# Kernel optimization log

Measured on AMD Instinct MI355X. Metric: run time of the kernel, lower is better.

Reference implementation:

```python
"""Hybrid bidirectional encoder trunk: DEPTH layers of parallel head groups (Hymba-style).

Each layer:
  x <- x + gate1(c) * W_out[ concat( ConformerConv(h), ShortGatedConv(h), DiffAttention(h) ) ],
       h = adaLN(RMSNorm(x); c), with all three groups read from one combined input projection h @ W_in
  x <- x + gate2(c) * SwiGLU(adaLN(RMSNorm(x); c))

Inputs:  x (BATCH, SEQ, D_MODEL) float32, c (BATCH, D_MODEL) float32, positions (SEQ,) int32,
         plus per-layer parameters stacked on a leading DEPTH axis.
Output:  (BATCH, SEQ, D_MODEL).
"""
import jax, jax.numpy as jnp
from jax import lax
import numpy as np

D_MODEL = 1024
BATCH = 32
SEQ = 2048
DEPTH = 4

CONF_WIDTH = D_MODEL // 4
CONF_KERNEL = 31
SC_WIDTH = D_MODEL // 4
SC_KERNEL = 3
ATTN_WIDTH = D_MODEL // 2
ATTN_HEADS = 4
V_HEAD_DIM = ATTN_WIDTH // ATTN_HEADS
QK_HEAD_DIM = V_HEAD_DIM // 2
D_MIX = CONF_WIDTH + SC_WIDTH + ATTN_WIDTH
QK_WIDTH = ATTN_HEADS * 2 * QK_HEAD_DIM
IN_WIDTH = 2 * CONF_WIDTH + 3 * SC_WIDTH + 2 * QK_WIDTH + ATTN_WIDTH
D_FF = -(-8 * D_MODEL // (3 * 256)) * 256
ROPE_THETA = 10000.0
Q_BLOCK = 128
EPS = 1e-6


def rms_norm(x, g):
    xf = x.astype(jnp.float32)
    y = xf * lax.rsqrt(jnp.mean(xf * xf, axis=-1, keepdims=True) + EPS)
    return (y * g.astype(jnp.float32)).astype(x.dtype)


def modulate(h, shift, scale):
    return h * (1.0 + scale[:, None, :]) + shift[:, None, :]


def depthwise_conv(u, w, b=None):
    k = w.shape[0]
    out = lax.conv_general_dilated(
        u, w[:, None, :].astype(u.dtype), window_strides=(1,),
        padding=[(k // 2, k // 2)], dimension_numbers=("NWC", "WIO", "NWC"),
        feature_group_count=u.shape[-1])
    if b is not None:
        out = out + b.astype(out.dtype)
    return out


def rope_tables(positions):
    inv_freq = ROPE_THETA ** (-jnp.arange(0, QK_HEAD_DIM, 2, dtype=jnp.float32) / QK_HEAD_DIM)
    ang = positions.astype(jnp.float32)[:, None] * inv_freq[None, :]
    ang = jnp.concatenate([ang, ang], axis=-1)
    return jnp.cos(ang), jnp.sin(ang)


def apply_rope(t, cos, sin):
    half = QK_HEAD_DIM // 2
    rot = jnp.concatenate([-t[..., half:], t[..., :half]], axis=-1)
    return t * cos[None, :, None, None, :] + rot * sin[None, :, None, None, :]


def conformer_conv(za, conv_w, conv_b, norm_g):
    val, gate = jnp.split(za, 2, axis=-1)
    u = val * jax.nn.sigmoid(gate)
    u = depthwise_conv(u, conv_w, conv_b)
    return jax.nn.silu(rms_norm(u, norm_g))


def short_gated_conv(zb, conv_w, norm_g):
    bg, cg, hv = jnp.split(zb, 3, axis=-1)
    y = bg * depthwise_conv(cg * hv, conv_w)
    return rms_norm(y, norm_g)


def diff_attention(zq, zk, zv, cos, sin, q_g, k_g, lq1, lk1, lq2, lk2, out_g, lambda_init):
    bsz, seq = zq.shape[0], zq.shape[1]
    q = zq.reshape(bsz, seq, ATTN_HEADS, 2, QK_HEAD_DIM)
    k = zk.reshape(bsz, seq, ATTN_HEADS, 2, QK_HEAD_DIM)
    v = zv.reshape(bsz, seq, ATTN_HEADS, V_HEAD_DIM)
    q = apply_rope(rms_norm(q, q_g), cos, sin) * (QK_HEAD_DIM ** -0.5)
    k = apply_rope(rms_norm(k, k_g), cos, sin)
    lam = (jnp.exp(jnp.sum(lq1.astype(jnp.float32) * lk1.astype(jnp.float32)))
           - jnp.exp(jnp.sum(lq2.astype(jnp.float32) * lk2.astype(jnp.float32)))
           + lambda_init)
    n_blk = seq // Q_BLOCK
    q_blocks = jnp.moveaxis(q.reshape(bsz, n_blk, Q_BLOCK, ATTN_HEADS, 2, QK_HEAD_DIM), 1, 0)

    def block(qb):
        s = jnp.einsum("bqhcd,bkhcd->bhcqk", qb, k).astype(jnp.float32)
        p = jax.nn.softmax(s, axis=-1)
        w = p[:, :, 0] - lam * p[:, :, 1]
        return jnp.einsum("bhqk,bkhe->bqhe", w, v.astype(jnp.float32))

    o = lax.map(block, q_blocks)
    o = jnp.moveaxis(o, 0, 1).reshape(bsz, seq, ATTN_HEADS, V_HEAD_DIM).astype(zv.dtype)
    o = rms_norm(o, out_g) * (1.0 - lambda_init)
    return o.reshape(bsz, seq, ATTN_WIDTH)


def swiglu(h, w_gate_up, w_down):
    g, u = jnp.split(h @ w_gate_up, 2, axis=-1)
    return (jax.nn.silu(g) * u) @ w_down


def setup_inputs(seed: int = 0) -> dict:
    key = jax.random.key(seed)
    ks = jax.random.split(key, 24)
    f32 = jnp.float32
    nrm = lambda k, shape, s: jax.random.normal(k, shape, f32) * s
    gain = lambda k, shape: 1.0 + 0.02 * jax.random.normal(k, shape, f32)
    L, D = DEPTH, D_MODEL
    return {
        "x": nrm(ks[0], (BATCH, SEQ, D), 1.0),
        "c": nrm(ks[1], (BATCH, D), 1.0),
        "positions": jnp.arange(SEQ, dtype=jnp.int32),
        "norm1_g": gain(ks[2], (L, D)),
        "norm2_g": gain(ks[3], (L, D)),
        "w_ada": nrm(ks[4], (L, D, 6 * D), D ** -0.5),
        "b_ada": nrm(ks[5], (L, 6 * D), 0.02),
        "w_in": nrm(ks[6], (L, D, IN_WIDTH), D ** -0.5),
        "conv_a_w": nrm(ks[7], (L, CONF_KERNEL, CONF_WIDTH), CONF_KERNEL ** -0.5),
        "conv_a_b": nrm(ks[8], (L, CONF_WIDTH), 0.02),
        "conv_a_norm_g": gain(ks[9], (L, CONF_WIDTH)),
        "conv_b_w": nrm(ks[10], (L, SC_KERNEL, SC_WIDTH), SC_KERNEL ** -0.5),
        "sc_norm_g": gain(ks[11], (L, SC_WIDTH)),
        "q_norm_g": gain(ks[12], (L, QK_HEAD_DIM)),
        "k_norm_g": gain(ks[13], (L, QK_HEAD_DIM)),
        "lam_q1": nrm(ks[14], (L, QK_HEAD_DIM), 0.1),
        "lam_k1": nrm(ks[15], (L, QK_HEAD_DIM), 0.1),
        "lam_q2": nrm(ks[16], (L, QK_HEAD_DIM), 0.1),
        "lam_k2": nrm(ks[17], (L, QK_HEAD_DIM), 0.1),
        "attn_norm_g": gain(ks[18], (L, V_HEAD_DIM)),
        "w_out": nrm(ks[19], (L, D_MIX, D), D_MIX ** -0.5),
        "w_gate_up": nrm(ks[20], (L, D, 2 * D_FF), D ** -0.5),
        "w_down": nrm(ks[21], (L, D_FF, D), D_FF ** -0.5),
    }


def reference(x, c, positions, norm1_g, norm2_g, w_ada, b_ada, w_in, conv_a_w, conv_a_b,
              conv_a_norm_g, conv_b_w, sc_norm_g, q_norm_g, k_norm_g, lam_q1, lam_k1,
              lam_q2, lam_k2, attn_norm_g, w_out, w_gate_up, w_down):
    cos, sin = rope_tables(positions)
    c_act = jax.nn.silu(c)
    split_idx = np.cumsum([2 * CONF_WIDTH, 3 * SC_WIDTH, QK_WIDTH, QK_WIDTH])
    for l in range(DEPTH):
        lambda_init = 0.8 - 0.6 * float(np.exp(-0.3 * l))
        mod = c_act @ w_ada[l] + b_ada[l]
        sh1, sc1, g1, sh2, sc2, g2 = jnp.split(mod, 6, axis=-1)

        h = modulate(rms_norm(x, norm1_g[l]), sh1, sc1)
        z = h @ w_in[l]
        za, zb, zq, zk, zv = jnp.split(z, split_idx, axis=-1)
        ya = conformer_conv(za, conv_a_w[l], conv_a_b[l], conv_a_norm_g[l])
        yb = short_gated_conv(zb, conv_b_w[l], sc_norm_g[l])
        yc = diff_attention(zq, zk, zv, cos, sin, q_norm_g[l], k_norm_g[l], lam_q1[l], lam_k1[l],
                            lam_q2[l], lam_k2[l], attn_norm_g[l], lambda_init)
        mix = jnp.concatenate([ya, yb, yc], axis=-1) @ w_out[l]
        x = x + g1[:, None, :] * mix

        h = modulate(rms_norm(x, norm2_g[l]), sh2, sc2)
        x = x + g2[:, None, :] * swiglu(h, w_gate_up[l], w_down[l])
    return x
```

## Files before the change

kernel.hip:

```cpp
#include <hip/hip_runtime.h>
#include <hip/hip_cooperative_groups.h>
#include <cstdio>
namespace cg = cooperative_groups;

#ifndef MK_MULTI
#define MK_MULTI 0
#endif

#define LAS __attribute__((address_space(3)))
#define DI __device__ __forceinline__
typedef unsigned short bf16_t;
typedef short bf16x8 __attribute__((ext_vector_type(8)));
typedef float f32x4 __attribute__((ext_vector_type(4)));
typedef float f32x2 __attribute__((ext_vector_type(2)));
typedef float f32x16 __attribute__((ext_vector_type(16)));
typedef unsigned u32x4 __attribute__((ext_vector_type(4)));
typedef unsigned u32x2 __attribute__((ext_vector_type(2)));
typedef __bf16 bf16x2n __attribute__((ext_vector_type(2)));

constexpr int NB = 32, SEQ = 2048, DM = 1024, MTOK = NB * SEQ, NL = 4, INW = 2816, DFF = 2816, GU = 2 * DFF;
constexpr int MODW = 6 * DM;
constexpr float EPS = 1e-6f;
constexpr float LOG2E = 1.4426950408889634f;
constexpr int LDS_BYTES = 131072 + 16;
constexpr int NPHASE = 1 + 8 * NL;

constexpr size_t WS_WT_IN = 0;
constexpr size_t WS_WT_OUT = WS_WT_IN + (size_t)NL * INW * DM * 2;
constexpr size_t WS_WT_GU = WS_WT_OUT + (size_t)NL * DM * DM * 2;
constexpr size_t WS_WT_DN = WS_WT_GU + (size_t)NL * GU * DM * 2;
constexpr size_t WS_MOD = WS_WT_DN + (size_t)NL * DM * DFF * 2;
constexpr size_t WS_ROPE = WS_MOD + (size_t)NL * NB * MODW * 4;
constexpr size_t WS_H = WS_ROPE + (size_t)2 * SEQ * 32 * 4;
constexpr size_t WS_Z = WS_H + (size_t)MTOK * DM * 2;
constexpr size_t WS_QH = WS_Z + (size_t)MTOK * INW * 2;
constexpr size_t WS_KH = WS_QH + (size_t)MTOK * 512 * 2;
constexpr size_t WS_MIX = WS_KH + (size_t)MTOK * 512 * 2;
constexpr size_t WS_BAR = WS_MIX + (size_t)MTOK * DM * 2;
constexpr size_t WS_END = WS_BAR + 16384;

struct Params {
    const float* x; const float* c; const int* pos;
    const float *norm1_g, *norm2_g, *w_ada, *b_ada, *w_in, *conv_a_w, *conv_a_b, *conv_a_norm_g, *conv_b_w, *sc_norm_g,
        *q_norm_g, *k_norm_g, *lam_q1, *lam_k1, *lam_q2, *lam_k2, *attn_norm_g, *w_out, *w_gate_up, *w_down;
    float* out; unsigned char* ws;
    int ph_lo, ph_hi;
};

DI unsigned pk2(float lo, float hi) { f32x2 v = {lo, hi}; return __builtin_bit_cast(unsigned, __builtin_convertvector(v, bf16x2n)); }
DI float bf_lo(unsigned u) { return __uint_as_float(u << 16); }
DI float bf_hi(unsigned u) { return __uint_as_float(u & 0xffff0000u); }
DI float wave_sum(float v) {
#pragma unroll
    for (int o = 1; o < 64; o <<= 1) v += __shfl_xor(v, o);
    return v;
}
DI float wave_max(float v) {
#pragma unroll
    for (int o = 1; o < 64; o <<= 1) v = fmaxf(v, __shfl_xor(v, o));
    return v;
}
DI int opq(int v) { asm volatile("" : "+v"(v)); return v; }
DI float sigmoidf_fast(float v) { return __builtin_amdgcn_rcpf(1.0f + __builtin_amdgcn_exp2f(-v * LOG2E)); }

namespace pg8 {
constexpr int BM = 256, BK = 64, HALF = 128, HTB = HALF * BK * 2, NXCD = 8, WGM = 8;
DI int lds_byte(int r, int c) { const int st = (r >> 4) * 2 + (c >> 5), rr = r & 15, cc = c & 31, ob = rr * 64 + cc * 2; return st * 1024 + (ob ^ (((ob >> 9) & 1) << 5)); }
DI void stage_rc(int b, int& R, int& C) { const int st = b / 1024, sb = b % 1024, swz = sb ^ (((sb >> 9) & 1) << 5); R = (st >> 1) * 16 + swz / 64; C = (st & 1) * 32 + (swz % 64) / 2; }
DI int perm32(int rho) { const int n = rho >> 4, i = rho & 15; return 8 * (i >> 2) + 4 * n + (i & 3); }
struct Unit { int pm, pn; };
struct Gemm { const bf16_t* A; const bf16_t* Bt; int M, N, K; };
struct StaticOrder {
    int nM, nN, nwg, G, c;
    DI void init(int M, int N, int G_, int c_) { nM = M / BM; nN = N / BM; nwg = nM * nN; G = G_; c = c_; }
    DI bool next(int i, Unit& u) const {
        const long L = (long)i * G + c; if (L >= nwg) return false;
        int wgid = (int)L; { const int q = nwg / NXCD, r = nwg % NXCD, xcd = wgid % NXCD, off = wgid / NXCD; wgid = (xcd < r ? xcd * (q + 1) : r * (q + 1) + (xcd - r) * q) + off; }
        const int nig = WGM * nN, gid = wgid / nig, fm = gid * WGM, gsz = (nM - fm) < WGM ? (nM - fm) : WGM;
        u.pm = fm + ((wgid % nig) % gsz); u.pn = (wgid % nig) / gsz; return true;
    }
};

struct EpiZ {
    static constexpr bool PERM = true;
    bf16_t* O; int ldc;
    DI void operator()(const f32x4 (&acc)[2][2][4][2], const Unit& u, int wr, int wc, int fr, int fq) const {
        const int row0 = u.pm * BM + wr * 64 + fr, col0 = u.pn * BM + wc * 32 + 8 * fq;
#pragma unroll
        for (int ai = 0; ai < 2; ++ai)
#pragma unroll
            for (int m = 0; m < 4; ++m) { bf16_t* rowp = O + (size_t)(row0 + ai * HALF + m * 16) * ldc + col0;
#pragma unroll
                for (int bj = 0; bj < 2; ++bj) { const f32x4 v0 = acc[ai][bj][m][0], v1 = acc[ai][bj][m][1];
                    u32x4 w; w.x = pk2(v0[0], v0[1]); w.y = pk2(v0[2], v0[3]); w.z = pk2(v1[0], v1[1]); w.w = pk2(v1[2], v1[3]);
                    *(u32x4*)(rowp + bj * HALF) = w; } }
    }
};
struct EpiRes {
    static constexpr bool PERM = false;
    const float* xin; float* xout; const float* gate;
    DI void operator()(const f32x4 (&acc)[2][2][4][2], const Unit& u, int wr, int wc, int fr, int fq) const {
        const int row0 = u.pm * BM + wr * 64 + fr, col0 = u.pn * BM + wc * 32 + 4 * fq, b = (u.pm * BM) / SEQ;
        f32x4 gv[2][2];
#pragma unroll
        for (int bj = 0; bj < 2; ++bj)
#pragma unroll
            for (int n = 0; n < 2; ++n) gv[bj][n] = *(const f32x4*)(gate + (size_t)b * MODW + col0 + bj * HALF + n * 16);
#pragma unroll
        for (int ai = 0; ai < 2; ++ai)
#pragma unroll
            for (int mp = 0; mp < 2; ++mp) {
                f32x4 xv[2][2][2];
#pragma unroll
                for (int mm = 0; mm < 2; ++mm) { const size_t off = (size_t)(row0 + ai * HALF + (2 * mp + mm) * 16) * DM + col0;
#pragma unroll
                    for (int bj = 0; bj < 2; ++bj)
#pragma unroll
                        for (int n = 0; n < 2; ++n) xv[mm][bj][n] = *(const f32x4*)(xin + off + bj * HALF + n * 16); }
#pragma unroll
                for (int mm = 0; mm < 2; ++mm) { const size_t off = (size_t)(row0 + ai * HALF + (2 * mp + mm) * 16) * DM + col0;
#pragma unroll
                    for (int bj = 0; bj < 2; ++bj)
#pragma unroll
                        for (int n = 0; n < 2; ++n) *(f32x4*)(xout + off + bj * HALF + n * 16) = xv[mm][bj][n] + gv[bj][n] * acc[ai][bj][2 * mp + mm][n]; }
                asm volatile("" ::: "memory");
            }
    }
};
struct EpiSwiGLU {
    static constexpr bool PERM = true;
    bf16_t* O;
    DI void operator()(const f32x4 (&acc)[2][2][4][2], const Unit& u, int wr, int wc, int fr, int fq) const {
        const int row0 = u.pm * BM + wr * 64 + fr, colh = u.pn * 128 + wc * 16 + 4 * fq;
#pragma unroll
        for (int ai = 0; ai < 2; ++ai)
#pragma unroll
            for (int m = 0; m < 4; ++m) { bf16_t* rowp = O + (size_t)(row0 + ai * HALF + m * 16) * DFF + colh;
#pragma unroll
                for (int bj = 0; bj < 2; ++bj) { const f32x4 g = acc[ai][bj][m][0], uu = acc[ai][bj][m][1];
                    float a[4];
#pragma unroll
                    for (int i = 0; i < 4; ++i) a[i] = g[i] * sigmoidf_fast(g[i]) * uu[i];
                    u32x2 w; w.x = pk2(a[0], a[1]); w.y = pk2(a[2], a[3]);
                    *(u32x2*)(rowp + bj * 64) = w; } }
    }
};

template <class Epi, class Sched>
DI void gemm_phase(LAS unsigned char* lds, const Gemm g, const Sched& S, const Epi& E) {
    const int tid = opq(threadIdx.x), wid = __builtin_amdgcn_readfirstlane(tid >> 6), lane = tid & 63, wr = wid >> 2, wc = wid & 3, fr = lane & 15, fq = lane >> 4;
    const int K = g.K, nt = K / BK;
    unsigned voffA[2], voffB[2];
#pragma unroll
    for (int i = 0; i < 2; ++i) { int R, C; stage_rc(tid * 16 + i * 8192, R, C); const int Rb = Epi::PERM ? ((R & ~31) + perm32(R & 31)) : R;
        voffA[i] = (unsigned)(R * K + C) * 2u; voffB[i] = (unsigned)(Rb * K + C) * 2u; }
    const size_t kstep = (size_t)(BK * 2);
    const size_t hstep = (size_t)HALF * K * 2;
    const size_t tstep = 2 * hstep;
    const unsigned ldsw = (unsigned)wid * 1024u;
    const int aoff = lds_byte(wr * 64 + fr, fq * 8), boff = lds_byte(wc * 32 + fr, fq * 8);
#define PG8_SA(b, h) (((b) * 2 + (h)) * HTB)
#define PG8_SB(b, h) ((4 + (b) * 2 + (h)) * HTB)
#define PG8_STAGE(bufoff, gbase, voff) do { _Pragma("unroll") for (int _i = 0; _i < 2; ++_i) \
        __builtin_amdgcn_global_load_lds((const unsigned*)((const char*)(gbase) + (voff)[_i]), (LAS unsigned*)(lds + (bufoff) + ldsw + _i * 8192), 16, 0, 0); } while (0)
#define PG8_LDA(dst, b, h) do { _Pragma("unroll") for (int m = 0; m < 4; ++m) _Pragma("unroll") for (int k = 0; k < 2; ++k) dst[m][k] = *(const LAS bf16x8*)(lds + PG8_SA(b, h) + aoff + m * 2048 + k * 1024); } while (0)
#define PG8_LDB(dst, b, h) do { _Pragma("unroll") for (int n = 0; n < 2; ++n) _Pragma("unroll") for (int k = 0; k < 2; ++k) dst[n][k] = *(const LAS bf16x8*)(lds + PG8_SB(b, h) + boff + n * 2048 + k * 1024); } while (0)
#define PG8_MMA(ai, bj, At, Bt) do { __builtin_amdgcn_s_setprio(1); _Pragma("unroll") for (int m = 0; m < 4; ++m) _Pragma("unroll") for (int n = 0; n < 2; ++n) _Pragma("unroll") for (int k = 0; k < 2; ++k) \
        acc[ai][bj][m][n] = __builtin_amdgcn_mfma_f32_16x16x32_bf16(Bt[n][k], At[m][k], acc[ai][bj][m][n], 0, 0, 0); __builtin_amdgcn_s_setprio(0); } while (0)
#define PG8_WAIT_V(n) asm volatile("s_waitcnt vmcnt(" #n ")" ::: "memory")
#define PG8_WAIT_L(n) asm volatile("s_waitcnt lgkmcnt(" #n ")" ::: "memory")
#define PG8_BAR __builtin_amdgcn_s_barrier()
#define PG8_SCHED __builtin_amdgcn_sched_barrier(0)
    Unit cur, nxt; int ui = 0;
    if (!S.next(0, cur)) return;
    f32x4 acc[2][2][4][2];
#pragma unroll
    for (int a = 0; a < 2; ++a)
#pragma unroll
        for (int b = 0; b < 2; ++b)
#pragma unroll
            for (int m = 0; m < 4; ++m)
#pragma unroll
                for (int n = 0; n < 2; ++n) acc[a][b][m][n] = (f32x4){0.f, 0.f, 0.f, 0.f};
    bf16x8 At[4][2], B0[2][2], B1[2][2];
    const char* cA = (const char*)g.A + (size_t)cur.pm * tstep; const char* cB = (const char*)g.Bt + (size_t)cur.pn * tstep;
    PG8_STAGE(PG8_SB(0, 0), cB, voffB); PG8_STAGE(PG8_SA(0, 0), cA, voffA); PG8_STAGE(PG8_SB(0, 1), cB + hstep, voffB); PG8_STAGE(PG8_SA(0, 1), cA + hstep, voffA);
    if (wr == 1) PG8_BAR;
    PG8_WAIT_V(4); PG8_BAR;
    PG8_STAGE(PG8_SB(1, 0), cB + kstep, voffB); PG8_STAGE(PG8_SA(1, 0), cA + kstep, voffA); PG8_STAGE(PG8_SB(1, 1), cB + hstep + kstep, voffB);
    PG8_WAIT_V(6); PG8_BAR;
    for (;;) {
        const bool has_next = S.next(ui + 1, nxt);
        const char* nA = has_next ? (const char*)g.A + (size_t)nxt.pm * tstep : cA; const char* nB = has_next ? (const char*)g.Bt + (size_t)nxt.pn * tstep : cB;
        for (int t = 0; t < nt; t += 2) {
            const bool last = (t == nt - 2);
            const char* a1 = cA + (size_t)(t + 1) * kstep;
            const char* a2 = last ? nA : cA + (size_t)(t + 2) * kstep; const char* b2 = last ? nB : cB + (size_t)(t + 2) * kstep;
            const char* a3 = a2 + kstep; const char* b3 = b2 + kstep;
            PG8_LDB(B0, 0, 0); PG8_SCHED; PG8_LDA(At, 0, 0); PG8_STAGE(PG8_SA(1, 1), a1 + hstep, voffA);
            PG8_WAIT_L(8); PG8_BAR; PG8_WAIT_L(0); PG8_MMA(0, 0, At, B0); PG8_BAR; PG8_SCHED;
            PG8_LDB(B1, 0, 1); PG8_STAGE(PG8_SB(0, 0), b2, voffB);
            PG8_BAR; PG8_WAIT_L(0); PG8_MMA(0, 1, At, B1); PG8_BAR;
            PG8_LDA(At, 0, 1); PG8_STAGE(PG8_SA(0, 0), a2, voffA);
            PG8_BAR; PG8_WAIT_L(0); PG8_MMA(1, 0, At, B0); PG8_BAR; PG8_SCHED;
            PG8_STAGE(PG8_SB(0, 1), b2 + hstep, voffB);
            PG8_WAIT_V(6); PG8_BAR; PG8_MMA(1, 1, At, B1); PG8_BAR;
            PG8_LDB(B0, 1, 0); PG8_SCHED; PG8_LDA(At, 1, 0); PG8_STAGE(PG8_SA(0, 1), a2 + hstep, voffA);
            PG8_WAIT_L(8); PG8_BAR; PG8_WAIT_L(0); PG8_MMA(0, 0, At, B0); PG8_BAR; PG8_SCHED;
            PG8_LDB(B1, 1, 1); PG8_STAGE(PG8_SB(1, 0), b3, voffB);
            PG8_BAR; PG8_WAIT_L(0); PG8_MMA(0, 1, At, B1); PG8_BAR;
            PG8_LDA(At, 1, 1); PG8_STAGE(PG8_SA(1, 0), a3, voffA);
            PG8_BAR; PG8_WAIT_L(0); PG8_MMA(1, 0, At, B0); PG8_BAR; PG8_SCHED;
            PG8_STAGE(PG8_SB(1, 1), b3 + hstep, voffB);
            PG8_WAIT_V(6); PG8_BAR; PG8_MMA(1, 1, At, B1); PG8_BAR;
        }
        E(acc, cur, wr, wc, fr, fq);
        if (!has_next) break;
#pragma unroll
        for (int a = 0; a < 2; ++a)
#pragma unroll
            for (int b = 0; b < 2; ++b)
#pragma unroll
                for (int m = 0; m < 4; ++m)
#pragma unroll
                    for (int n = 0; n < 2; ++n) acc[a][b][m][n] = (f32x4){0.f, 0.f, 0.f, 0.f};
        cur = nxt; cA = nA; cB = nB; ++ui;
    }
    PG8_WAIT_V(0);
    if (wr == 0) PG8_BAR;
    PG8_BAR;
#undef PG8_SA
#undef PG8_SB
#undef PG8_STAGE
#undef PG8_LDA
#undef PG8_LDB
#undef PG8_MMA
#undef PG8_WAIT_V
#undef PG8_WAIT_L
#undef PG8_BAR
#undef PG8_SCHED
}
}

template <int MODE>
DI int wrow_map(int n) { if (MODE == 0) return n; const int isu = n >= DFF ? 1 : 0, j = n - isu * DFF; return 8 * (j >> 2) + 4 * isu + (j & 3); }
template <int MODE>
DI void p0_transpose_item(const float* W, int K, int N, bf16_t* WT, LAS float* scr, int item, int lane) {
    const int nblk = N / 32, kb = item / nblk, nb = item % nblk, k0 = 64 * kb, n0 = 32 * nb;
#pragma unroll 8
    for (int i = 0; i < 32; ++i) { const int kk = 2 * i + (lane >> 5); scr[kk * 33 + (lane & 31)] = W[(size_t)(k0 + kk) * N + n0 + (lane & 31)]; }
    asm volatile("s_waitcnt lgkmcnt(0)" ::: "memory");
    const int c = lane & 7;
#pragma unroll
    for (int j = 0; j < 4; ++j) { const int n = (lane >> 3) + 8 * j; const LAS float* s = scr + (8 * c) * 33 + n;
        u32x4 o; o.x = pk2(s[0 * 33], s[1 * 33]); o.y = pk2(s[2 * 33], s[3 * 33]); o.z = pk2(s[4 * 33], s[5 * 33]); o.w = pk2(s[6 * 33], s[7 * 33]);
        *(u32x4*)(WT + (size_t)wrow_map<MODE>(n0 + n) * K + k0 + 8 * c) = o; }
    asm volatile("s_waitcnt lgkmcnt(0)" ::: "memory");
}

DI void phase0(const Params& p, LAS unsigned char* lds) {
    const int tid = opq(threadIdx.x), lane = tid & 63, wave = tid >> 6, G = gridDim.x;
    {
        LAS float* cact = (LAS float*)lds;
        float* mod = (float*)(p.ws + WS_MOD);
        constexpr int NITEM = NL * (MODW / 64);
        for (int it = blockIdx.x; it < NITEM; it += G) {
            const int l = it / (MODW / 64), n0 = (it % (MODW / 64)) * 64;
            for (int idx = tid; idx < NB * DM; idx += 512) { const int k = idx >> 5, b = idx & 31; const float v = p.c[b * DM + k]; cact[idx] = v * sigmoidf_fast(v); }
            __syncthreads();
            float acc[32];
#pragma unroll
            for (int b = 0; b < 32; ++b) acc[b] = 0.f;
            const float* wp = p.w_ada + ((size_t)l * DM + 128 * wave) * MODW + n0 + lane;
            const LAS f32x4* cp = (const LAS f32x4*)(cact + (128 * wave) * 32);
#pragma unroll 8
            for (int kk = 0; kk < 128; ++kk) {
                const float wv = wp[(size_t)kk * MODW];
#pragma unroll
                for (int q = 0; q < 8; ++q) { const f32x4 cv = cp[kk * 8 + q]; acc[4 * q] += cv[0] * wv; acc[4 * q + 1] += cv[1] * wv; acc[4 * q + 2] += cv[2] * wv; acc[4 * q + 3] += cv[3] * wv; }
            }
            __syncthreads();
            LAS float* red = (LAS float*)lds;
#pragma unroll
            for (int b = 0; b < 32; ++b) red[(wave * 32 + b) * 64 + lane] = acc[b];
            __syncthreads();
#pragma unroll
            for (int j = 0; j < 4; ++j) { const int o = tid + 512 * j, b = o >> 6, n = o & 63; float s = p.b_ada[l * MODW + n0 + n];
#pragma unroll
                for (int w = 0; w < 8; ++w) s += red[(w * 32 + b) * 64 + n];
                mod[((size_t)l * NB + b) * MODW + n0 + n] = s; }
            __syncthreads();
        }
    }
    {
        LAS float* scr = (LAS float*)(lds + wave * 16384);
        const int gw = blockIdx.x * 8 + wave, NGW = G * 8;
        constexpr int I_IN = (DM / 64) * (INW / 32), I_OUT = (DM / 64) * (DM / 32), I_GU = (DM / 64) * (GU / 32), I_DN = (DFF / 64) * (DM / 32);
        constexpr int PER_L = I_IN + I_OUT + I_GU + I_DN;
        for (int it = gw; it < NL * PER_L; it += NGW) {
            const int l = it / PER_L; int r = it % PER_L;
            if (r < I_IN) { p0_transpose_item<0>(p.w_in + (size_t)l * DM * INW, DM, INW, (bf16_t*)(p.ws + WS_WT_IN) + (size_t)l * INW * DM, scr, r, lane); continue; } r -= I_IN;
            if (r < I_OUT) { p0_transpose_item<0>(p.w_out + (size_t)l * DM * DM, DM, DM, (bf16_t*)(p.ws + WS_WT_OUT) + (size_t)l * DM * DM, scr, r, lane); continue; } r -= I_OUT;
            if (r < I_GU) { p0_transpose_item<1>(p.w_gate_up + (size_t)l * DM * GU, DM, GU, (bf16_t*)(p.ws + WS_WT_GU) + (size_t)l * GU * DM, scr, r, lane); continue; } r -= I_GU;
            p0_transpose_item<0>(p.w_down + (size_t)l * DFF * DM, DFF, DM, (bf16_t*)(p.ws + WS_WT_DN) + (size_t)l * DM * DFF, scr, r, lane);
        }
    }
    {
        float* rc = (float*)(p.ws + WS_ROPE); float* rs = rc + SEQ * 32;
        for (int idx = blockIdx.x * 512 + tid; idx < SEQ * 32; idx += G * 512) {
            const int s = idx >> 5, i = idx & 31;
            const double inv = exp2(-(double)i * (13.287712379549449 / 32.0));
            const double rev = (double)p.pos[s] * inv * 0.15915494309189535;
            const float fr = (float)(rev - floor(rev));
            rc[idx] = __builtin_amdgcn_cosf(fr); rs[idx] = __builtin_amdgcn_sinf(fr);
        }
    }
}

DI void phase_norm(const float* x, const float* g, const float* modl, int sh_off, int sc_off, bf16_t* H) {
    const int tid = opq(threadIdx.x), lane = tid & 63, wave = tid >> 6, NGW = gridDim.x * 8;
    for (int rb = blockIdx.x * 8 + wave; rb < MTOK / 32; rb += NGW) {
        const int b = (rb * 32) / SEQ;
        f32x4 gs[4], sh[4];
#pragma unroll
        for (int j = 0; j < 4; ++j) { const int col = 4 * lane + 256 * j;
            const f32x4 gg = *(const f32x4*)(g + col), sc = *(const f32x4*)(modl + (size_t)b * MODW + sc_off + col);
            gs[j] = gg * (sc + 1.0f); sh[j] = *(const f32x4*)(modl + (size_t)b * MODW + sh_off + col); }
        for (int r = 0; r < 32; ++r) {
            const size_t row = (size_t)rb * 32 + r;
            const f32x4* xr = (const f32x4*)(x + row * DM) + lane;
            f32x4 v[4]; float s = 0.f;
#pragma unroll
            for (int j = 0; j < 4; ++j) { v[j] = xr[64 * j]; s += (v[j][0] * v[j][0] + v[j][1] * v[j][1]) + (v[j][2] * v[j][2] + v[j][3] * v[j][3]); }
            const float rstd = rsqrtf(wave_sum(s) * (1.f / DM) + EPS);
            u32x2* o8 = (u32x2*)(H + row * DM) + lane;
#pragma unroll
            for (int j = 0; j < 4; ++j) { const f32x4 y = v[j] * rstd * gs[j] + sh[j]; u32x2 w; w.x = pk2(y[0], y[1]); w.y = pk2(y[2], y[3]); o8[64 * j] = w; }
        }
    }
}

DI void phase_prep(const Params& p, int l, LAS unsigned char* lds) {
    const int tid = opq(threadIdx.x), lane = tid & 63, wave = tid >> 6, G = gridDim.x;
    const bf16_t* Z = (const bf16_t*)(p.ws + WS_Z);
    bf16_t* MIX = (bf16_t*)(p.ws + WS_MIX); bf16_t* QH = (bf16_t*)(p.ws + WS_QH); bf16_t* KH = (bf16_t*)(p.ws + WS_KH);
    const float* rc = (const float*)(p.ws + WS_ROPE); const float* rs = rc + SEQ * 32;
    LAS float* U = (LAS float*)lds;
    LAS float* CV = (LAS float*)(lds + 65536);
    const int cch = tid & 255, th = tid >> 8;
    float cw[31];
#pragma unroll
    for (int j = 0; j < 31; ++j) cw[j] = p.conv_a_w[((size_t)l * 31 + j) * 256 + cch];
    const float cbias = p.conv_a_b[l * 256 + cch];
    const f32x4 ga = *(const f32x4*)(p.conv_a_norm_g + l * 256 + 4 * lane);
    const f32x4 gb = *(const f32x4*)(p.sc_norm_g + l * 256 + 4 * lane);
    f32x4 wb[3];
#pragma unroll
    for (int j = 0; j < 3; ++j) wb[j] = *(const f32x4*)(p.conv_b_w + ((size_t)l * 3 + j) * 256 + 4 * lane);
    const int sub = lane & 7, d0 = sub * 8, dp = d0 ^ 32;
    float gq[8], gk[8], gqp[8], gkp[8];
#pragma unroll
    for (int i = 0; i < 8; ++i) { gq[i] = p.q_norm_g[l * 64 + d0 + i]; gk[i] = p.k_norm_g[l * 64 + d0 + i]; gqp[i] = p.q_norm_g[l * 64 + dp + i]; gkp[i] = p.k_norm_g[l * 64 + dp + i]; }
    const float qscale = LOG2E * 0.125f;
    const float sgn = (sub < 4) ? -1.f : 1.f;

    for (int it = blockIdx.x; it < MTOK / 32; it += G) {
        const int b = it >> 6, t0 = (it & 63) * 32;
        const size_t tokbase = (size_t)b * SEQ;
        for (int ci = tid; ci < 62 * 32; ci += 512) {
            const int row = ci >> 5, ch8 = ci & 31, tok = t0 - 15 + row;
            f32x4 o0 = {0.f, 0.f, 0.f, 0.f}, o1 = o0;
            if (tok >= 0 && tok < SEQ) {
                const bf16_t* zp = Z + (tokbase + tok) * INW + ch8 * 8;
                const u32x4 v = *(const u32x4*)zp, gt = *(const u32x4*)(zp + 256);
                o0[0] = bf_lo(v.x) * sigmoidf_fast(bf_lo(gt.x)); o0[1] = bf_hi(v.x) * sigmoidf_fast(bf_hi(gt.x));
                o0[2] = bf_lo(v.y) * sigmoidf_fast(bf_lo(gt.y)); o0[3] = bf_hi(v.y) * sigmoidf_fast(bf_hi(gt.y));
                o1[0] = bf_lo(v.z) * sigmoidf_fast(bf_lo(gt.z)); o1[1] = bf_hi(v.z) * sigmoidf_fast(bf_hi(gt.z));
                o1[2] = bf_lo(v.w) * sigmoidf_fast(bf_lo(gt.w)); o1[3] = bf_hi(v.w) * sigmoidf_fast(bf_hi(gt.w));
            }
            *(LAS f32x4*)(U + row * 256 + ch8 * 8) = o0; *(LAS f32x4*)(U + row * 256 + ch8 * 8 + 4) = o1;
        }
        __syncthreads();
#pragma unroll 1
        for (int chunk = 0; chunk < 2; ++chunk) {
            const int tb = th * 16 + chunk * 8;
            float uu[38];
#pragma unroll
            for (int i = 0; i < 38; ++i) uu[i] = U[(tb + i) * 256 + cch];
#pragma unroll
            for (int t = 0; t < 8; ++t) { float a = cbias;
#pragma unroll
                for (int j = 0; j < 31; ++j) a += cw[j] * uu[t + j];
                CV[(tb + t) * 256 + cch] = a; }
        }
        __syncthreads();
#pragma unroll
        for (int q = 0; q < 4; ++q) { const int t = wave * 4 + q;
            const f32x4 v = *(const LAS f32x4*)(CV + t * 256 + 4 * lane);
            const float ss = wave_sum((v[0] * v[0] + v[1] * v[1]) + (v[2] * v[2] + v[3] * v[3]));
            const f32x4 y = v * rsqrtf(ss * (1.f / 256.f) + EPS) * ga;
            f32x4 o;
#pragma unroll
            for (int i = 0; i < 4; ++i) o[i] = y[i] * sigmoidf_fast(y[i]);
            u32x2 w; w.x = pk2(o[0], o[1]); w.y = pk2(o[2], o[3]);
            *(u32x2*)(MIX + (tokbase + t0 + t) * DM + 4 * lane) = w; }
        {
            const int tw = t0 + wave * 4;
            f32x4 mrow[6], bgv[4];
#pragma unroll
            for (int r = 0; r < 6; ++r) { const int tok = tw - 1 + r; mrow[r] = (f32x4){0.f, 0.f, 0.f, 0.f};
                if (tok >= 0 && tok < SEQ) { const bf16_t* zp = Z + (tokbase + tok) * INW + 512 + 4 * lane;
                    const u32x2 cg = *(const u32x2*)(zp + 256), hv = *(const u32x2*)(zp + 512);
                    mrow[r][0] = bf_lo(cg.x) * bf_lo(hv.x); mrow[r][1] = bf_hi(cg.x) * bf_hi(hv.x); mrow[r][2] = bf_lo(cg.y) * bf_lo(hv.y); mrow[r][3] = bf_hi(cg.y) * bf_hi(hv.y);
                    if (r >= 1 && r <= 4) { const u32x2 bg = *(const u32x2*)zp; bgv[r - 1][0] = bf_lo(bg.x); bgv[r - 1][1] = bf_hi(bg.x); bgv[r - 1][2] = bf_lo(bg.y); bgv[r - 1][3] = bf_hi(bg.y); } } }
#pragma unroll
            for (int q = 0; q < 4; ++q) {
                const f32x4 y = bgv[q] * (wb[0] * mrow[q] + wb[1] * mrow[q + 1] + wb[2] * mrow[q + 2]);
                const float ss = wave_sum((y[0] * y[0] + y[1] * y[1]) + (y[2] * y[2] + y[3] * y[3]));
                const f32x4 o = y * rsqrtf(ss * (1.f / 256.f) + EPS) * gb;
                u32x2 w; w.x = pk2(o[0], o[1]); w.y = pk2(o[2], o[3]);
                *(u32x2*)(MIX + (tokbase + tw + q) * DM + 256 + 4 * lane) = w; }
        }
#pragma unroll 1
        for (int q = 0; q < 4; ++q) {
            const int ts = t0 + wave * 4 + q; const size_t tok = tokbase + ts;
            const f32x4 c0 = *(const f32x4*)(rc + ts * 32 + (sub & 3) * 8), c1 = *(const f32x4*)(rc + ts * 32 + (sub & 3) * 8 + 4);
            const f32x4 s0 = *(const f32x4*)(rs + ts * 32 + (sub & 3) * 8), s1 = *(const f32x4*)(rs + ts * 32 + (sub & 3) * 8 + 4);
            const float cs[8] = {c0[0], c0[1], c0[2], c0[3], c1[0], c1[1], c1[2], c1[3]};
            const float sn[8] = {s0[0], s0[1], s0[2], s0[3], s1[0], s1[1], s1[2], s1[3]};
#pragma unroll
            for (int qk = 0; qk < 2; ++qk) {
                const u32x4 raw = *(const u32x4*)(Z + tok * INW + 1280 + qk * 512 + lane * 8);
                float t[8] = {bf_lo(raw.x), bf_hi(raw.x), bf_lo(raw.y), bf_hi(raw.y), bf_lo(raw.z), bf_hi(raw.z), bf_lo(raw.w), bf_hi(raw.w)};
                float ss = 0.f;
#pragma unroll
                for (int i = 0; i < 8; ++i) ss += t[i] * t[i];
                ss += __shfl_xor(ss, 1); ss += __shfl_xor(ss, 2); ss += __shfl_xor(ss, 4);
                const float rstd = rsqrtf(ss * (1.f / 64.f) + EPS) * (qk == 0 ? qscale : 1.f);
                float o[8];
#pragma unroll
                for (int i = 0; i < 8; ++i) {
                    const float tp = __shfl_xor(t[i], 4);
                    const float a = t[i] * rstd * (qk == 0 ? gq[i] : gk[i]), bp = tp * rstd * (qk == 0 ? gqp[i] : gkp[i]);
                    o[i] = a * cs[i] + sgn * bp * sn[i];
                }
                u32x4 w; w.x = pk2(o[0], o[1]); w.y = pk2(o[2], o[3]); w.z = pk2(o[4], o[5]); w.w = pk2(o[6], o[7]);
                *(u32x4*)((qk == 0 ? QH : KH) + tok * 512 + lane * 8) = w;
            }
        }
        __syncthreads();
    }
}

constexpr int KROW = 272, VROW = 144, KBYTES = 64 * KROW, VBYTES = 128 * VROW, ABUF = KBYTES + VBYTES;
#define MFMA32(a, b, c) __builtin_amdgcn_mfma_f32_32x32x16_bf16((a), (b), (c), 0, 0, 0)

DI void phase_attn(const Params& p, int l, float lambda_init, LAS unsigned char* lds) {
    const int tid = opq(threadIdx.x), lane = tid & 63, wave = tid >> 6, G = gridDim.x, r = lane & 31, h = lane >> 5;
    const int rg = wave >> 1, hf = wave & 1;
    const bf16_t* Z = (const bf16_t*)(p.ws + WS_Z);
    const bf16_t* QH = (const bf16_t*)(p.ws + WS_QH); const bf16_t* KH = (const bf16_t*)(p.ws + WS_KH);
    bf16_t* MIX = (bf16_t*)(p.ws + WS_MIX);
    const float sa = wave_sum(p.lam_q1[l * 64 + lane] * p.lam_k1[l * 64 + lane]), sb = wave_sum(p.lam_q2[l * 64 + lane] * p.lam_k2[l * 64 + lane]);
    const float lam = expf(sa) - expf(sb) + lambda_init;
    const float oscale = 1.0f - lambda_init;
    const int kkey = tid >> 3, kch = tid & 7;
    const int vkp = tid & 31, vec = tid >> 5;
    const int vk = 2 * vkp, vkq = vk & 15;
    const int vpos = (vk & ~15) + 8 * ((vkq >> 2) & 1) + (vkq & 3) + 4 * (vkq >> 3);
    const int vcu = (G % 8 == 0) ? ((blockIdx.x & 7) * (G >> 3) + (blockIdx.x >> 3)) : blockIdx.x;
    LAS float* X = (LAS float*)lds + rg * (128 * 32);

    for (int it = vcu; it < NB * 4 * 16; it += G) {
        const int qblk = it & 15, head = (it >> 4) & 3, b = it >> 6;
        const size_t tokb = (size_t)b * SEQ;
        const size_t qtok = tokb + qblk * 128 + rg * 32 + r;
        bf16x8 qf[4];
#pragma unroll
        for (int kk = 0; kk < 4; ++kk) qf[kk] = *(const bf16x8*)(QH + qtok * 512 + head * 128 + hf * 64 + kk * 16 + h * 8);
        f32x16 o[4];
#pragma unroll
        for (int eb = 0; eb < 4; ++eb)
#pragma unroll
            for (int i = 0; i < 16; ++i) o[eb][i] = 0.f;
        float lsum = 0.f;
        const bf16_t* kg = KH + (tokb + kkey) * 512 + head * 128 + kch * 16;
        const bf16_t* vg = Z + (tokb + vk) * INW + 2304 + head * 128 + vec * 8;
        u32x4 kr0 = *(const u32x4*)kg, kr1 = *(const u32x4*)(kg + 8);
        u32x4 vr0 = *(const u32x4*)vg, vr1 = *(const u32x4*)(vg + INW);
#define ATT_WRITE(buf) do { LAS unsigned char* kb_ = lds + (buf) * ABUF; LAS unsigned char* vb_ = kb_ + KBYTES; \
            *(LAS u32x4*)(kb_ + kkey * KROW + kch * 32) = kr0; *(LAS u32x4*)(kb_ + kkey * KROW + kch * 32 + 16) = kr1; \
            _Pragma("unroll") for (int i_ = 0; i_ < 4; ++i_) { \
                *(LAS unsigned*)(vb_ + (vec * 8 + 2 * i_) * VROW + vpos * 2) = (vr0[i_] & 0xffffu) | (vr1[i_] << 16); \
                *(LAS unsigned*)(vb_ + (vec * 8 + 2 * i_ + 1) * VROW + vpos * 2) = (vr0[i_] >> 16) | (vr1[i_] & 0xffff0000u); } } while (0)
        ATT_WRITE(0);
        __syncthreads();
#pragma unroll 1
        for (int t = 0; t < SEQ / 64; ++t) {
            const bool more = (t + 1 < SEQ / 64);
            if (more) { const bf16_t* kg2 = kg + (size_t)(t + 1) * 64 * 512; const bf16_t* vg2 = vg + (size_t)(t + 1) * 64 * INW;
                kr0 = *(const u32x4*)kg2; kr1 = *(const u32x4*)(kg2 + 8); vr0 = *(const u32x4*)vg2; vr1 = *(const u32x4*)(vg2 + INW); }
            const LAS unsigned char* kb = lds + (t & 1) * ABUF; const LAS unsigned char* vb = kb + KBYTES;
#pragma unroll
            for (int kbk = 0; kbk < 2; ++kbk) {
                f32x16 s;
#pragma unroll
                for (int i = 0; i < 16; ++i) s[i] = 0.f;
#pragma unroll
                for (int kk = 0; kk < 4; ++kk) { const bf16x8 a = *(const LAS bf16x8*)(kb + (kbk * 32 + r) * KROW + hf * 128 + kk * 32 + h * 16); s = MFMA32(a, qf[kk], s); }
                float ls = 0.f;
#pragma unroll
                for (int i = 0; i < 16; ++i) { s[i] = __builtin_amdgcn_exp2f(s[i]); ls += s[i]; }
                lsum += ls;
                bf16x8 pf[2];
#pragma unroll
                for (int st = 0; st < 2; ++st) { u32x4 w; w.x = pk2(s[8 * st], s[8 * st + 1]); w.y = pk2(s[8 * st + 2], s[8 * st + 3]); w.z = pk2(s[8 * st + 4], s[8 * st + 5]); w.w = pk2(s[8 * st + 6], s[8 * st + 7]);
                    pf[st] = __builtin_bit_cast(bf16x8, w); }
#pragma unroll
                for (int st = 0; st < 2; ++st)
#pragma unroll
                    for (int eb = 0; eb < 4; ++eb) { const bf16x8 vf = *(const LAS bf16x8*)(vb + (eb * 32 + r) * VROW + (kbk * 2 + st) * 32 + h * 16);
                        o[eb] = MFMA32(vf, pf[st], o[eb]); }
            }
            if (more) ATT_WRITE((t + 1) & 1);
            __syncthreads();
        }
        const float lt = lsum + __shfl_xor(lsum, 32);
        if (hf == 1) {
            const float sc1 = lam / lt;
#pragma unroll
            for (int eb = 0; eb < 4; ++eb)
#pragma unroll
                for (int i = 0; i < 16; ++i) X[(eb * 32 + (i & 3) + 8 * (i >> 2) + 4 * h) * 32 + r] = o[eb][i] * sc1;
        }
        __syncthreads();
        if (hf == 0) {
            const float i0 = 1.0f / lt;
            float ss = 0.f;
#pragma unroll
            for (int eb = 0; eb < 4; ++eb)
#pragma unroll
                for (int i = 0; i < 16; ++i) { const float v = o[eb][i] * i0 - X[(eb * 32 + (i & 3) + 8 * (i >> 2) + 4 * h) * 32 + r]; o[eb][i] = v; ss += v * v; }
            ss += __shfl_xor(ss, 32);
            const float rn = rsqrtf(ss * (1.f / 128.f) + EPS) * oscale;
            bf16_t* orow = MIX + qtok * DM + 512 + head * 128;
#pragma unroll
            for (int eb = 0; eb < 4; ++eb)
#pragma unroll
                for (int g4 = 0; g4 < 4; ++g4) { const int e = eb * 32 + 8 * g4 + 4 * h;
                    const f32x4 gg = *(const f32x4*)(p.attn_norm_g + l * 128 + e);
                    u32x2 w; w.x = pk2(o[eb][4 * g4] * rn * gg[0], o[eb][4 * g4 + 1] * rn * gg[1]); w.y = pk2(o[eb][4 * g4 + 2] * rn * gg[2], o[eb][4 * g4 + 3] * rn * gg[3]);
                    *(u32x2*)(orow + e) = w; }
        }
        __syncthreads();
    }
#undef ATT_WRITE
}

#define XB_TMO      128
#define XB_XCNT(j)  (256  + 64 * (j))
#define XB_XSUB(j)  (1280 + 64 * (j))
#define XB_XGEN(j)  (2304 + 64 * (j))
#define XB_TOP      3328
#define XB_TOPGEN   3392
#define XCD_BAR_WORDS 3456
#define XB_SPIN_CAP (1u << 20)
DI unsigned xb_ld(unsigned* p)              { return __hip_atomic_load(p, __ATOMIC_RELAXED, __HIP_MEMORY_SCOPE_AGENT); }
DI unsigned xb_add(unsigned* p, unsigned v) { return __hip_atomic_fetch_add(p, v, __ATOMIC_RELAXED, __HIP_MEMORY_SCOPE_AGENT); }
DI unsigned xb_xcc_id() { return (unsigned)__builtin_amdgcn_s_getreg((3 << 11) | 20) & 0xFu; }
#define XB_SPIN(cond, bar) do { unsigned _sp = 0; while (cond) { __builtin_amdgcn_s_sleep(1); \
    if ((++_sp & 255u) == 0u) { if (xb_ld(&(bar)[XB_TMO])) break; if (_sp > XB_SPIN_CAP) { atomicAdd(&(bar)[XB_TMO], 1u); break; } } } } while (0)
struct XcdBarrier { unsigned* bar; unsigned x; volatile LAS unsigned* st; };
DI XcdBarrier xcd_barrier_post(unsigned* bar, volatile LAS unsigned* st) {
    XcdBarrier b; b.bar = bar; b.x = xb_xcc_id(); b.st = st;
    if (threadIdx.x == 0) (void)xb_add(&bar[XB_XCNT(b.x)], 1u);
    return b;
}
DI void xcd_barrier_complete(unsigned* bar, unsigned x, unsigned& nloc, unsigned& nx) {
    const unsigned G = gridDim.x * gridDim.y * gridDim.z;
    unsigned sum, cnt, mine, sp = 0u;
    for (;;) {
        sum = 0u; cnt = 0u; mine = 0u;
#pragma unroll
        for (unsigned j = 0; j < 16; ++j) { const unsigned c = xb_ld(&bar[XB_XCNT(j)]); sum += c; cnt += (c > 0u) ? 1u : 0u; mine = (j == x) ? c : mine; }
        if (sum == G) break;
        __builtin_amdgcn_s_sleep(1);
        if ((++sp & 255u) == 0u) { if (xb_ld(&bar[XB_TMO])) break; if (sp > XB_SPIN_CAP) { atomicAdd(&bar[XB_TMO], 1u); break; } }
    }
    nloc = mine > 0u ? mine : 1u; nx = cnt > 0u ? cnt : 1u;
}
DI void xcd_barrier(const XcdBarrier& b) {
    asm volatile("s_waitcnt vmcnt(0)" ::: "memory");
    __syncthreads();
    if (threadIdx.x == 0) {
        unsigned* bar = b.bar;
        __builtin_amdgcn_s_waitcnt(0);
        unsigned nloc = b.st[0], nx = b.st[1];
        if (nloc == 0u) { xcd_barrier_complete(bar, b.x, nloc, nx); b.st[0] = nloc; b.st[1] = nx; }
        const unsigned old = xb_add(&bar[XB_XSUB(b.x)], 1u);
        const unsigned gen = old / nloc;
        if (old + 1u == (gen + 1u) * nloc) {
            __builtin_amdgcn_fence(__ATOMIC_RELEASE, "agent");
            asm volatile("s_waitcnt vmcnt(0)" ::: "memory");
            const unsigned og = xb_add(&bar[XB_TOP], 1u);
            const unsigned tg = og / nx;
            if (og + 1u == (tg + 1u) * nx) xb_add(&bar[XB_TOPGEN], 1u);
            else XB_SPIN(xb_ld(&bar[XB_TOPGEN]) == tg, bar);
            __builtin_amdgcn_fence(__ATOMIC_ACQUIRE, "agent");
            xb_add(&bar[XB_XGEN(b.x)], 1u);
            asm volatile("s_waitcnt vmcnt(0)" ::: "memory");
        } else {
            XB_SPIN(xb_ld(&bar[XB_XGEN(b.x)]) == gen, bar);
            __builtin_amdgcn_fence(__ATOMIC_ACQUIRE, "agent");
            asm volatile("s_waitcnt vmcnt(0)" ::: "memory");
        }
    }
    __syncthreads();
}

__global__ void __launch_bounds__(512, 2) fwd_megakernel(Params p) {
    extern __shared__ __attribute__((aligned(16))) unsigned char shm[];
    LAS unsigned char* lds = (LAS unsigned char*)shm;
    cg::grid_group grid = cg::this_grid();
    const int G = gridDim.x, c = blockIdx.x;
    float* mod = (float*)(p.ws + WS_MOD);
    bf16_t* H = (bf16_t*)(p.ws + WS_H); bf16_t* Zb = (bf16_t*)(p.ws + WS_Z); bf16_t* MIX = (bf16_t*)(p.ws + WS_MIX);
    volatile LAS unsigned* bst = (volatile LAS unsigned*)(lds + 131072);
    if (threadIdx.x < 4) bst[threadIdx.x] = 0u;
    __syncthreads();
    const XcdBarrier xb = xcd_barrier_post((unsigned*)(p.ws + WS_BAR), bst);
    for (int ph = p.ph_lo; ph < p.ph_hi; ++ph) {
        if (ph > p.ph_lo) { if (ph == p.ph_lo + 1) grid.sync(); else xcd_barrier(xb); }
        if (ph == 0) { phase0(p, lds); continue; }
        const int l = (ph - 1) >> 3, sub = (ph - 1) & 7;
#ifdef PROBE_SUB
        for (int rep = 0; rep < ((sub == PROBE_SUB) ? 2 : 1); ++rep) { if (rep) xcd_barrier(xb);
#endif
        const float* modl = mod + (size_t)l * NB * MODW;
        const float* xcur = (l == 0) ? p.x : p.out;
        if (sub == 0) { phase_norm(xcur, p.norm1_g + l * DM, modl, 0, DM, H); }
        else if (sub == 1) { pg8::StaticOrder S; S.init(MTOK, INW, G, c); pg8::Gemm g{H, (const bf16_t*)(p.ws + WS_WT_IN) + (size_t)l * INW * DM, MTOK, INW, DM};
            pg8::EpiZ E{Zb, INW}; pg8::gemm_phase(lds, g, S, E); }
        else if (sub == 2) { phase_prep(p, l, lds); }
        else if (sub == 3) { const float lambda_init = 0.8f - 0.6f * expf(-0.3f * (float)l); phase_attn(p, l, lambda_init, lds); }
        else if (sub == 4 || sub == 7) {
            pg8::StaticOrder S; S.init(MTOK, DM, G, c);
            pg8::Gemm g; pg8::EpiRes E;
            if (sub == 4) { g = pg8::Gemm{MIX, (const bf16_t*)(p.ws + WS_WT_OUT) + (size_t)l * DM * DM, MTOK, DM, DM}; E = pg8::EpiRes{xcur, p.out, modl + 2 * DM}; }
            else { g = pg8::Gemm{Zb, (const bf16_t*)(p.ws + WS_WT_DN) + (size_t)l * DM * DFF, MTOK, DM, DFF}; E = pg8::EpiRes{p.out, p.out, modl + 5 * DM}; }
            pg8::gemm_phase(lds, g, S, E); }
        else if (sub == 5) { phase_norm(p.out, p.norm2_g + l * DM, modl, 3 * DM, 4 * DM, H); }
        else { pg8::StaticOrder S; S.init(MTOK, GU, G, c); pg8::Gemm g{H, (const bf16_t*)(p.ws + WS_WT_GU) + (size_t)l * GU * DM, MTOK, GU, DM};
            pg8::EpiSwiGLU E{Zb}; pg8::gemm_phase(lds, g, S, E); }
#ifdef PROBE_SUB
        }
#endif
    }
}

extern "C" void kernel_launch(void* const* d_in, const int* in_sizes, int n_in, void* d_out, int out_size, void* d_ws, size_t ws_size, hipStream_t stream) {
    static int grid = 0;
    if (grid == 0) {
        if (n_in != 23 || ws_size < WS_END) { fprintf(stderr, "kernel_launch: unexpected n_in %d or ws_size %zu < %zu\n", n_in, ws_size, (size_t)WS_END); grid = -1; return; }
        int dev = 0, cus = 0, per_cu = 0;
        if (hipGetDevice(&dev) != hipSuccess || hipDeviceGetAttribute(&cus, hipDeviceAttributeMultiprocessorCount, dev) != hipSuccess) { grid = -1; return; }
        if (hipFuncSetAttribute((const void*)fwd_megakernel, hipFuncAttributeMaxDynamicSharedMemorySize, LDS_BYTES) != hipSuccess) { fprintf(stderr, "kernel_launch: hipFuncSetAttribute failed\n"); grid = -1; return; }
        if (hipOccupancyMaxActiveBlocksPerMultiprocessor(&per_cu, (const void*)fwd_megakernel, 512, LDS_BYTES) != hipSuccess || per_cu < 1) { fprintf(stderr, "kernel_launch: occupancy query says %d\n", per_cu); per_cu = 1; }
        (void)hipGetLastError();
        grid = cus;
    }
    if (grid < 0) return;
    if (hipMemsetAsync((char*)d_ws + WS_BAR, 0, 16384, stream) != hipSuccess) { fprintf(stderr, "kernel_launch: memset of the barrier word failed\n"); return; }
    Params p{};
    p.x = (const float*)d_in[0]; p.c = (const float*)d_in[1]; p.pos = (const int*)d_in[2];
    p.norm1_g = (const float*)d_in[3]; p.norm2_g = (const float*)d_in[4]; p.w_ada = (const float*)d_in[5]; p.b_ada = (const float*)d_in[6];
    p.w_in = (const float*)d_in[7]; p.conv_a_w = (const float*)d_in[8]; p.conv_a_b = (const float*)d_in[9]; p.conv_a_norm_g = (const float*)d_in[10];
    p.conv_b_w = (const float*)d_in[11]; p.sc_norm_g = (const float*)d_in[12]; p.q_norm_g = (const float*)d_in[13]; p.k_norm_g = (const float*)d_in[14];
    p.lam_q1 = (const float*)d_in[15]; p.lam_k1 = (const float*)d_in[16]; p.lam_q2 = (const float*)d_in[17]; p.lam_k2 = (const float*)d_in[18];
    p.attn_norm_g = (const float*)d_in[19]; p.w_out = (const float*)d_in[20]; p.w_gate_up = (const float*)d_in[21]; p.w_down = (const float*)d_in[22];
    p.out = (float*)d_out; p.ws = (unsigned char*)d_ws;
#if MK_MULTI
    for (int ph = 0; ph < NPHASE; ++ph) {
        p.ph_lo = ph; p.ph_hi = ph + 1;
        hipLaunchKernelGGL(fwd_megakernel, dim3(grid), dim3(512), LDS_BYTES, stream, p);
    }
#else
    p.ph_lo = 0; p.ph_hi = NPHASE;
    void* args[] = {&p};
    hipError_t e = hipLaunchCooperativeKernel((const void*)fwd_megakernel, dim3(grid), dim3(512), args, LDS_BYTES, stream);
    if (e != hipSuccess) fprintf(stderr, "kernel_launch: cooperative launch failed: %s (grid %d)\n", hipGetErrorString(e), grid);
#endif
}
```

Baseline: 10.66 ms.

## Fold RMSNorm/adaLN into GEMM epilogues and fuse QK norm+RoPE into input projection

Removes the standalone norm phases by having residual GEMM epilogues emit per-row partial sums of squares and gamma-scaled bf16 activations, with rstd and modulation shift applied in the next GEMM's epilogue via precomputed per-batch shifted weights. The Q/K RMSNorm and RoPE move into the input-projection epilogue through a permuted weight layout, and prep and attention merge into one phase. The residual stream is kept in fp16 rather than fp32. Attention gets double-register K/V prefetch with transposed LDS reads, and phase0 and the RoPE tables are reworked. This cuts phases and memory traffic but adds fp16 residual precision risk and complex layout coupling.

```diff
diff --git a/kernel.hip b/kernel.hip
--- a/kernel.hip
+++ b/kernel.hip
@@ -17,13 +17,16 @@
 typedef unsigned u32x4 __attribute__((ext_vector_type(4)));
 typedef unsigned u32x2 __attribute__((ext_vector_type(2)));
 typedef __bf16 bf16x2n __attribute__((ext_vector_type(2)));
+typedef _Float16 h16x8 __attribute__((ext_vector_type(8)));
+typedef _Float16 h16x4 __attribute__((ext_vector_type(4)));
+typedef float f32x8 __attribute__((ext_vector_type(8)));
 
 constexpr int NB = 32, SEQ = 2048, DM = 1024, MTOK = NB * SEQ, NL = 4, INW = 2816, DFF = 2816, GU = 2 * DFF;
 constexpr int MODW = 6 * DM;
 constexpr float EPS = 1e-6f;
 constexpr float LOG2E = 1.4426950408889634f;
 constexpr int LDS_BYTES = 131072 + 16;
-constexpr int NPHASE = 1 + 8 * NL;
+constexpr int NPHASE = 2 + 5 * NL;
 
 constexpr size_t WS_WT_IN = 0;
 constexpr size_t WS_WT_OUT = WS_WT_IN + (size_t)NL * INW * DM * 2;
@@ -36,7 +39,12 @@
 constexpr size_t WS_QH = WS_Z + (size_t)MTOK * INW * 2;
 constexpr size_t WS_KH = WS_QH + (size_t)MTOK * 512 * 2;
 constexpr size_t WS_MIX = WS_KH + (size_t)MTOK * 512 * 2;
-constexpr size_t WS_BAR = WS_MIX + (size_t)MTOK * DM * 2;
+constexpr size_t WS_ROWSS = WS_MIX + (size_t)MTOK * DM * 2;
+constexpr size_t WS_SHW_IN = WS_ROWSS + (size_t)NL * 2 * MTOK * 16 * 4;
+constexpr size_t WS_SHW_GU = WS_SHW_IN + (size_t)NL * NB * INW * 4;
+constexpr size_t WS_GM = WS_SHW_GU + (size_t)NL * NB * GU * 4;
+constexpr size_t WS_X16 = WS_GM + (size_t)NL * 2 * NB * DM * 4;
+constexpr size_t WS_BAR = WS_X16 + (size_t)MTOK * DM * 2;
 constexpr size_t WS_END = WS_BAR + 16384;
 
 struct Params {
@@ -81,63 +89,139 @@
     }
 };
 
+DI void row_rstd8(const float* rowss, int row0, int fq, float (&rstd)[2][4]) {
+    f32x4 pr[2][4];
+#pragma unroll
+    for (int ai = 0; ai < 2; ++ai)
+#pragma unroll
+        for (int m = 0; m < 4; ++m) pr[ai][m] = *(const f32x4*)(rowss + (size_t)(row0 + ai * HALF + m * 16) * 16 + 4 * fq);
+#pragma unroll
+    for (int ai = 0; ai < 2; ++ai)
+#pragma unroll
+        for (int m = 0; m < 4; ++m) { float t = (pr[ai][m][0] + pr[ai][m][1]) + (pr[ai][m][2] + pr[ai][m][3]);
+            t += __shfl_xor(t, 16); t += __shfl_xor(t, 32);
+            rstd[ai][m] = rsqrtf(t * (1.f / DM) + EPS); }
+}
 struct EpiZ {
     static constexpr bool PERM = true;
-    bf16_t* O; int ldc;
+    bf16_t* O; int ldc; const float* rowss; const float* shw;
+    bf16_t* QH; bf16_t* KH; const float* gq; const float* gk; const float* rc; const float* rs;
     DI void operator()(const f32x4 (&acc)[2][2][4][2], const Unit& u, int wr, int wc, int fr, int fq) const {
-        const int row0 = u.pm * BM + wr * 64 + fr, col0 = u.pn * BM + wc * 32 + 8 * fq;
-#pragma unroll
-        for (int ai = 0; ai < 2; ++ai)
-#pragma unroll
-            for (int m = 0; m < 4; ++m) { bf16_t* rowp = O + (size_t)(row0 + ai * HALF + m * 16) * ldc + col0;
-#pragma unroll
-                for (int bj = 0; bj < 2; ++bj) { const f32x4 v0 = acc[ai][bj][m][0], v1 = acc[ai][bj][m][1];
-                    u32x4 w; w.x = pk2(v0[0], v0[1]); w.y = pk2(v0[2], v0[3]); w.z = pk2(v1[0], v1[1]); w.w = pk2(v1[2], v1[3]);
-                    *(u32x4*)(rowp + bj * HALF) = w; } }
+        const int row0 = u.pm * BM + wr * 64 + fr, col0 = u.pn * BM + wc * 32 + 8 * fq, b = (u.pm * BM) / SEQ;
+        float rstd8[2][4]; row_rstd8(rowss, row0, fq, rstd8);
+        const float* svp = shw + (size_t)b * ldc + col0;
+        if (u.pn < 5 || u.pn > 8) {
+            f32x4 sv[2][2];
+#pragma unroll
+            for (int bj = 0; bj < 2; ++bj)
+#pragma unroll
+                for (int n = 0; n < 2; ++n) sv[bj][n] = *(const f32x4*)(svp + bj * HALF + 4 * n);
+#pragma unroll
+            for (int ai = 0; ai < 2; ++ai)
+#pragma unroll
+                for (int m = 0; m < 4; ++m) { const int row = row0 + ai * HALF + m * 16; bf16_t* rowp = O + (size_t)row * ldc + col0;
+                    const float rstd = rstd8[ai][m];
+#pragma unroll
+                    for (int bj = 0; bj < 2; ++bj) { const f32x4 v0 = acc[ai][bj][m][0] * rstd + sv[bj][0], v1 = acc[ai][bj][m][1] * rstd + sv[bj][1];
+                        u32x4 w; w.x = pk2(v0[0], v0[1]); w.y = pk2(v0[2], v0[3]); w.z = pk2(v1[0], v1[1]); w.w = pk2(v1[2], v1[3]);
+                        *(u32x4*)(rowp + bj * HALF) = w; } }
+        } else {
+            const int gi = (u.pn - 5) * 4 + wc, isk = gi >> 3, hd = (gi >> 1) & 3, hfh = gi & 1;
+            const float* gg = isk ? gk : gq; bf16_t* dst = (isk ? KH : QH) + hd * 128 + hfh * 64 + 4 * fq;
+            const float qs = isk ? 1.0f : LOG2E * 0.125f;
+#pragma unroll
+            for (int ai = 0; ai < 2; ++ai)
+#pragma unroll
+                for (int m = 0; m < 4; ++m) { const int row = row0 + ai * HALF + m * 16, spos = row & (SEQ - 1);
+                    const float rstd = rstd8[ai][m];
+                    f32x4 lo[2], hi[2]; float ss = 0.f;
+#pragma unroll
+                    for (int bj = 0; bj < 2; ++bj) { const f32x4 v0 = acc[ai][bj][m][0] * rstd + *(const f32x4*)(svp + bj * HALF), v1 = acc[ai][bj][m][1] * rstd + *(const f32x4*)(svp + bj * HALF + 4);
+                        lo[bj] = (f32x4){v0[0], v0[2], v1[0], v1[2]}; hi[bj] = (f32x4){v0[1], v0[3], v1[1], v1[3]};
+                        ss += ((v0[0] * v0[0] + v0[1] * v0[1]) + (v0[2] * v0[2] + v0[3] * v0[3])) + ((v1[0] * v1[0] + v1[1] * v1[1]) + (v1[2] * v1[2] + v1[3] * v1[3])); }
+                    ss += __shfl_xor(ss, 16); ss += __shfl_xor(ss, 32);
+                    const float rg = rsqrtf(ss * (1.f / 64.f) + EPS) * qs;
+#pragma unroll
+                    for (int bj = 0; bj < 2; ++bj) {
+                        const f32x4 glo = *(const f32x4*)(gg + bj * 16 + fq * 4), ghi = *(const f32x4*)(gg + 32 + bj * 16 + fq * 4);
+                        const f32x4 c4 = *(const f32x4*)(rc + spos * 32 + bj * 16 + fq * 4), s4 = *(const f32x4*)(rs + spos * 32 + bj * 16 + fq * 4);
+                        const f32x4 a = lo[bj] * rg * glo, bb = hi[bj] * rg * ghi;
+                        const f32x4 olo = a * c4 - bb * s4, ohi = bb * c4 + a * s4;
+                        u32x2 w0, w1; w0.x = pk2(olo[0], olo[1]); w0.y = pk2(olo[2], olo[3]); w1.x = pk2(ohi[0], ohi[1]); w1.y = pk2(ohi[2], ohi[3]);
+                        *(u32x2*)(dst + (size_t)row * 512 + bj * 16) = w0; *(u32x2*)(dst + (size_t)row * 512 + 32 + bj * 16) = w1; }
+                    asm volatile("" ::: "memory"); }
+        }
     }
 };
 struct EpiRes {
-    static constexpr bool PERM = false;
-    const float* xin; float* xout; const float* gate;
+    static constexpr bool PERM = true;
+    const _Float16* xin; _Float16* xout; float* xout32; const float* gate; const float* gm; bf16_t* Hout; float* rowss_out;
     DI void operator()(const f32x4 (&acc)[2][2][4][2], const Unit& u, int wr, int wc, int fr, int fq) const {
-        const int row0 = u.pm * BM + wr * 64 + fr, col0 = u.pn * BM + wc * 32 + 4 * fq, b = (u.pm * BM) / SEQ;
-        f32x4 gv[2][2];
+        const int row0 = u.pm * BM + wr * 64 + fr, col0 = u.pn * BM + wc * 32 + 8 * fq, b = (u.pm * BM) / SEQ;
+        const bool nxt = gm != nullptr, o32 = xout32 != nullptr;
+        f32x4 gv[2][2], gmv[2][2];
 #pragma unroll
         for (int bj = 0; bj < 2; ++bj)
 #pragma unroll
-            for (int n = 0; n < 2; ++n) gv[bj][n] = *(const f32x4*)(gate + (size_t)b * MODW + col0 + bj * HALF + n * 16);
-#pragma unroll
-        for (int ai = 0; ai < 2; ++ai)
-#pragma unroll
-            for (int mp = 0; mp < 2; ++mp) {
-                f32x4 xv[2][2][2];
-#pragma unroll
-                for (int mm = 0; mm < 2; ++mm) { const size_t off = (size_t)(row0 + ai * HALF + (2 * mp + mm) * 16) * DM + col0;
-#pragma unroll
-                    for (int bj = 0; bj < 2; ++bj)
-#pragma unroll
-                        for (int n = 0; n < 2; ++n) xv[mm][bj][n] = *(const f32x4*)(xin + off + bj * HALF + n * 16); }
-#pragma unroll
-                for (int mm = 0; mm < 2; ++mm) { const size_t off = (size_t)(row0 + ai * HALF + (2 * mp + mm) * 16) * DM + col0;
-#pragma unroll
-                    for (int bj = 0; bj < 2; ++bj)
-#pragma unroll
-                        for (int n = 0; n < 2; ++n) *(f32x4*)(xout + off + bj * HALF + n * 16) = xv[mm][bj][n] + gv[bj][n] * acc[ai][bj][2 * mp + mm][n]; }
-                asm volatile("" ::: "memory");
+            for (int n = 0; n < 2; ++n) { gv[bj][n] = *(const f32x4*)(gate + (size_t)b * MODW + col0 + bj * HALF + 4 * n);
+                gmv[bj][n] = nxt ? *(const f32x4*)(gm + (size_t)b * DM + col0 + bj * HALF + 4 * n) : (f32x4){0.f, 0.f, 0.f, 0.f}; }
+        h16x8 xv[2][2];
+#define ER_LOAD(rnd) do { const size_t off_ = (size_t)(row0 + ((rnd) >> 2) * HALF + ((rnd) & 3) * 16) * DM + col0; \
+            _Pragma("unroll") for (int bj = 0; bj < 2; ++bj) xv[(rnd) & 1][bj] = *(const h16x8*)(xin + off_ + bj * HALF); } while (0)
+        ER_LOAD(0); ER_LOAD(1);
+        float ssum[4] = {0.f, 0.f, 0.f, 0.f};
+#pragma unroll
+        for (int rnd = 0; rnd < 8; ++rnd) {
+            const int ai = rnd >> 2, m = rnd & 3;
+            const size_t off = (size_t)(row0 + ai * HALF + m * 16) * DM + col0;
+            f32x4 x0[2], x1[2];
+#pragma unroll
+            for (int bj = 0; bj < 2; ++bj) { const f32x8 xf = __builtin_convertvector(xv[rnd & 1][bj], f32x8);
+                x0[bj] = (f32x4){xf[0], xf[1], xf[2], xf[3]} + gv[bj][0] * acc[ai][bj][m][0]; x1[bj] = (f32x4){xf[4], xf[5], xf[6], xf[7]} + gv[bj][1] * acc[ai][bj][m][1]; }
+            if (rnd + 2 < 8) ER_LOAD(rnd + 2);
+#pragma unroll
+            for (int bj = 0; bj < 2; ++bj) {
+                if (o32) { *(f32x4*)(xout32 + off + bj * HALF) = x0[bj]; *(f32x4*)(xout32 + off + bj * HALF + 4) = x1[bj]; }
+                else { const f32x8 xf = {x0[bj][0], x0[bj][1], x0[bj][2], x0[bj][3], x1[bj][0], x1[bj][1], x1[bj][2], x1[bj][3]};
+                    *(h16x8*)(xout + off + bj * HALF) = __builtin_convertvector(xf, h16x8); }
+                if (nxt) {
+                    ssum[m] += ((x0[bj][0] * x0[bj][0] + x0[bj][1] * x0[bj][1]) + (x0[bj][2] * x0[bj][2] + x0[bj][3] * x0[bj][3])) + ((x1[bj][0] * x1[bj][0] + x1[bj][1] * x1[bj][1]) + (x1[bj][2] * x1[bj][2] + x1[bj][3] * x1[bj][3]));
+                    const f32x4 h0 = x0[bj] * gmv[bj][0], h1 = x1[bj] * gmv[bj][1];
+                    u32x4 w; w.x = pk2(h0[0], h0[1]); w.y = pk2(h0[2], h0[3]); w.z = pk2(h1[0], h1[1]); w.w = pk2(h1[2], h1[3]);
+                    *(u32x4*)(Hout + off + bj * HALF) = w; } }
+            asm volatile("" ::: "memory");
+            if (nxt && m == 3) {
+                const bool hi2 = (fq & 2) != 0, hi1 = (fq & 1) != 0;
+                const float t0 = hi2 ? ssum[0] : ssum[2], t1 = hi2 ? ssum[1] : ssum[3], k0 = hi2 ? ssum[2] : ssum[0], k1 = hi2 ? ssum[3] : ssum[1];
+                const float a0 = k0 + __shfl_xor(t0, 32), a1 = k1 + __shfl_xor(t1, 32);
+                const float t = hi1 ? a0 : a1, k = hi1 ? a1 : a0;
+                const float rsum = k + __shfl_xor(t, 16);
+                rowss_out[(size_t)(u.pm * BM + ai * HALF + wr * 64 + fq * 16 + fr) * 16 + u.pn * 4 + wc] = rsum;
+#pragma unroll
+                for (int i = 0; i < 4; ++i) ssum[i] = 0.f;
             }
+        }
+#undef ER_LOAD
     }
 };
 struct EpiSwiGLU {
     static constexpr bool PERM = true;
-    bf16_t* O;
+    bf16_t* O; const float* rowss; const float* shw;
     DI void operator()(const f32x4 (&acc)[2][2][4][2], const Unit& u, int wr, int wc, int fr, int fq) const {
-        const int row0 = u.pm * BM + wr * 64 + fr, colh = u.pn * 128 + wc * 16 + 4 * fq;
+        const int row0 = u.pm * BM + wr * 64 + fr, colh = u.pn * 128 + wc * 16 + 4 * fq, b = (u.pm * BM) / SEQ;
+        f32x4 sv[2][2];
+#pragma unroll
+        for (int bj = 0; bj < 2; ++bj)
+#pragma unroll
+            for (int n = 0; n < 2; ++n) sv[bj][n] = *(const f32x4*)(shw + (size_t)b * GU + 2 * colh + bj * HALF + 4 * n);
+        float rstd8[2][4]; row_rstd8(rowss, row0, fq, rstd8);
 #pragma unroll
         for (int ai = 0; ai < 2; ++ai)
 #pragma unroll
-            for (int m = 0; m < 4; ++m) { bf16_t* rowp = O + (size_t)(row0 + ai * HALF + m * 16) * DFF + colh;
-#pragma unroll
-                for (int bj = 0; bj < 2; ++bj) { const f32x4 g = acc[ai][bj][m][0], uu = acc[ai][bj][m][1];
+            for (int m = 0; m < 4; ++m) { const int row = row0 + ai * HALF + m * 16; bf16_t* rowp = O + (size_t)row * DFF + colh;
+                const float rstd = rstd8[ai][m];
+#pragma unroll
+                for (int bj = 0; bj < 2; ++bj) { const f32x4 g = acc[ai][bj][m][0] * rstd + sv[bj][0], uu = acc[ai][bj][m][1] * rstd + sv[bj][1];
                     float a[4];
 #pragma unroll
                     for (int i = 0; i < 4; ++i) a[i] = g[i] * sigmoidf_fast(g[i]) * uu[i];
@@ -243,12 +327,20 @@
 }
 
 template <int MODE>
-DI int wrow_map(int n) { if (MODE == 0) return n; const int isu = n >= DFF ? 1 : 0, j = n - isu * DFF; return 8 * (j >> 2) + 4 * isu + (j & 3); }
+DI int wrow_map(int n) {
+    if (MODE == 0) return n;
+    if (MODE == 2) { if (n < 1280 || n >= 2304) return n;
+        const int gi = (n - 1280) >> 6, d = (n - 1280) & 63, hi = d >> 5, f = d & 31, bj = f >> 4, fq = (f >> 2) & 3, jj = f & 3;
+        return 256 * (5 + (gi >> 2)) + 128 * bj + 32 * (gi & 3) + 8 * fq + 2 * jj + hi; }
+    const int isu = n >= DFF ? 1 : 0, j = n - isu * DFF; return 8 * (j >> 2) + 4 * isu + (j & 3); }
 template <int MODE>
 DI void p0_transpose_item(const float* W, int K, int N, bf16_t* WT, LAS float* scr, int item, int lane) {
     const int nblk = N / 32, kb = item / nblk, nb = item % nblk, k0 = 64 * kb, n0 = 32 * nb;
-#pragma unroll 8
-    for (int i = 0; i < 32; ++i) { const int kk = 2 * i + (lane >> 5); scr[kk * 33 + (lane & 31)] = W[(size_t)(k0 + kk) * N + n0 + (lane & 31)]; }
+    float wv[32];
+#pragma unroll
+    for (int i = 0; i < 32; ++i) wv[i] = W[(size_t)(k0 + 2 * i + (lane >> 5)) * N + n0 + (lane & 31)];
+#pragma unroll
+    for (int i = 0; i < 32; ++i) scr[(2 * i + (lane >> 5)) * 33 + (lane & 31)] = wv[i];
     asm volatile("s_waitcnt lgkmcnt(0)" ::: "memory");
     const int c = lane & 7;
 #pragma unroll
@@ -273,11 +365,16 @@
             for (int b = 0; b < 32; ++b) acc[b] = 0.f;
             const float* wp = p.w_ada + ((size_t)l * DM + 128 * wave) * MODW + n0 + lane;
             const LAS f32x4* cp = (const LAS f32x4*)(cact + (128 * wave) * 32);
-#pragma unroll 8
-            for (int kk = 0; kk < 128; ++kk) {
-                const float wv = wp[(size_t)kk * MODW];
-#pragma unroll
-                for (int q = 0; q < 8; ++q) { const f32x4 cv = cp[kk * 8 + q]; acc[4 * q] += cv[0] * wv; acc[4 * q + 1] += cv[1] * wv; acc[4 * q + 2] += cv[2] * wv; acc[4 * q + 3] += cv[3] * wv; }
+#pragma unroll 1
+            for (int kk0 = 0; kk0 < 128; kk0 += 32) {
+                float wv[32];
+#pragma unroll
+                for (int i = 0; i < 32; ++i) wv[i] = wp[(size_t)(kk0 + i) * MODW];
+#pragma unroll
+                for (int i = 0; i < 32; ++i) {
+#pragma unroll
+                    for (int q = 0; q < 8; ++q) { const f32x4 cv = cp[(kk0 + i) * 8 + q]; acc[4 * q] += cv[0] * wv[i]; acc[4 * q + 1] += cv[1] * wv[i]; acc[4 * q + 2] += cv[2] * wv[i]; acc[4 * q + 3] += cv[3] * wv[i]; }
+                }
             }
             __syncthreads();
             LAS float* red = (LAS float*)lds;
@@ -299,7 +396,7 @@
         constexpr int PER_L = I_IN + I_OUT + I_GU + I_DN;
         for (int it = gw; it < NL * PER_L; it += NGW) {
             const int l = it / PER_L; int r = it % PER_L;
-            if (r < I_IN) { p0_transpose_item<0>(p.w_in + (size_t)l * DM * INW, DM, INW, (bf16_t*)(p.ws + WS_WT_IN) + (size_t)l * INW * DM, scr, r, lane); continue; } r -= I_IN;
+            if (r < I_IN) { p0_transpose_item<2>(p.w_in + (size_t)l * DM * INW, DM, INW, (bf16_t*)(p.ws + WS_WT_IN) + (size_t)l * INW * DM, scr, r, lane); continue; } r -= I_IN;
             if (r < I_OUT) { p0_transpose_item<0>(p.w_out + (size_t)l * DM * DM, DM, DM, (bf16_t*)(p.ws + WS_WT_OUT) + (size_t)l * DM * DM, scr, r, lane); continue; } r -= I_OUT;
             if (r < I_GU) { p0_transpose_item<1>(p.w_gate_up + (size_t)l * DM * GU, DM, GU, (bf16_t*)(p.ws + WS_WT_GU) + (size_t)l * GU * DM, scr, r, lane); continue; } r -= I_GU;
             p0_transpose_item<0>(p.w_down + (size_t)l * DFF * DM, DFF, DM, (bf16_t*)(p.ws + WS_WT_DN) + (size_t)l * DM * DFF, scr, r, lane);
@@ -309,7 +406,9 @@
         float* rc = (float*)(p.ws + WS_ROPE); float* rs = rc + SEQ * 32;
         for (int idx = blockIdx.x * 512 + tid; idx < SEQ * 32; idx += G * 512) {
             const int s = idx >> 5, i = idx & 31;
-            const double inv = exp2(-(double)i * (13.287712379549449 / 32.0));
+            double inv = 1.0, bpow = 0.7498942093324559;
+#pragma unroll
+            for (int bit = 0; bit < 5; ++bit) { if ((i >> bit) & 1) inv *= bpow; bpow *= bpow; }
             const double rev = (double)p.pos[s] * inv * 0.15915494309189535;
             const float fr = (float)(rev - floor(rev));
             rc[idx] = __builtin_amdgcn_cosf(fr); rs[idx] = __builtin_amdgcn_sinf(fr);
@@ -317,25 +416,68 @@
     }
 }
 
-DI void phase_norm(const float* x, const float* g, const float* modl, int sh_off, int sc_off, bf16_t* H) {
-    const int tid = opq(threadIdx.x), lane = tid & 63, wave = tid >> 6, NGW = gridDim.x * 8;
-    for (int rb = blockIdx.x * 8 + wave; rb < MTOK / 32; rb += NGW) {
-        const int b = (rb * 32) / SEQ;
-        f32x4 gs[4], sh[4];
-#pragma unroll
-        for (int j = 0; j < 4; ++j) { const int col = 4 * lane + 256 * j;
-            const f32x4 gg = *(const f32x4*)(g + col), sc = *(const f32x4*)(modl + (size_t)b * MODW + sc_off + col);
-            gs[j] = gg * (sc + 1.0f); sh[j] = *(const f32x4*)(modl + (size_t)b * MODW + sh_off + col); }
-        for (int r = 0; r < 32; ++r) {
-            const size_t row = (size_t)rb * 32 + r;
-            const f32x4* xr = (const f32x4*)(x + row * DM) + lane;
-            f32x4 v[4]; float s = 0.f;
-#pragma unroll
-            for (int j = 0; j < 4; ++j) { v[j] = xr[64 * j]; s += (v[j][0] * v[j][0] + v[j][1] * v[j][1]) + (v[j][2] * v[j][2] + v[j][3] * v[j][3]); }
-            const float rstd = rsqrtf(wave_sum(s) * (1.f / DM) + EPS);
-            u32x2* o8 = (u32x2*)(H + row * DM) + lane;
-#pragma unroll
-            for (int j = 0; j < 4; ++j) { const f32x4 y = v[j] * rstd * gs[j] + sh[j]; u32x2 w; w.x = pk2(y[0], y[1]); w.y = pk2(y[2], y[3]); o8[64 * j] = w; }
+DI void phase_pre(const Params& p) {
+    const int tid = opq(threadIdx.x), lane = tid & 63, wave = tid >> 6, G = gridDim.x, NGW = G * 8, gw = blockIdx.x * 8 + wave;
+    const float* mod = (const float*)(p.ws + WS_MOD);
+    {
+        const int r = lane & 31, h = lane >> 5;
+        constexpr int NBLK_IN = INW / 32, NBLK_GU = GU / 32, PER_L = NBLK_IN + NBLK_GU;
+        for (int it = gw; it < NL * PER_L; it += NGW) {
+            const int l = it / PER_L, q = it % PER_L; const bool isgu = q >= NBLK_IN; const int nb = isgu ? q - NBLK_IN : q;
+            const bf16_t* W = isgu ? (const bf16_t*)(p.ws + WS_WT_GU) + ((size_t)l * GU + nb * 32 + r) * DM : (const bf16_t*)(p.ws + WS_WT_IN) + ((size_t)l * INW + nb * 32 + r) * DM;
+            const float* sh = mod + ((size_t)l * NB + r) * MODW + (isgu ? 3 * DM : 0);
+            f32x16 acc;
+#pragma unroll
+            for (int i = 0; i < 16; ++i) acc[i] = 0.f;
+#pragma unroll 8
+            for (int ks = 0; ks < DM / 16; ++ks) {
+                const int k0 = ks * 16 + h * 8;
+                const bf16x8 bfrag = *(const bf16x8*)(W + k0);
+                const f32x4 s0 = *(const f32x4*)(sh + k0), s1 = *(const f32x4*)(sh + k0 + 4);
+                u32x4 a; a.x = pk2(s0[0], s0[1]); a.y = pk2(s0[2], s0[3]); a.z = pk2(s1[0], s1[1]); a.w = pk2(s1[2], s1[3]);
+                acc = __builtin_amdgcn_mfma_f32_32x32x16_bf16(__builtin_bit_cast(bf16x8, a), bfrag, acc, 0, 0, 0);
+            }
+            float* o = isgu ? (float*)(p.ws + WS_SHW_GU) + (size_t)l * NB * GU : (float*)(p.ws + WS_SHW_IN) + (size_t)l * NB * INW;
+            const int ld = isgu ? GU : INW;
+#pragma unroll
+            for (int i = 0; i < 16; ++i) o[(size_t)((i & 3) + 8 * (i >> 2) + 4 * h) * ld + nb * 32 + r] = acc[i];
+        }
+    }
+    {
+        float* gm = (float*)(p.ws + WS_GM);
+        for (int idx = blockIdx.x * 512 + tid; idx < NL * 2 * NB * DM; idx += G * 512) {
+            const int k = idx & 1023, b = (idx >> 10) & 31, sx = (idx >> 15) & 1, l = idx >> 16;
+            const float g = (sx ? p.norm2_g : p.norm1_g)[l * DM + k], sc = mod[((size_t)l * NB + b) * MODW + (sx ? 4 : 1) * DM + k];
+            gm[idx] = g * (1.0f + sc);
+        }
+    }
+    {
+        bf16_t* H = (bf16_t*)(p.ws + WS_H); float* rowss = (float*)(p.ws + WS_ROWSS);
+        for (int rb = gw; rb < MTOK / 32; rb += NGW) {
+            const int b = (rb * 32) / SEQ;
+            f32x4 gs[4];
+#pragma unroll
+            for (int j = 0; j < 4; ++j) { const int col = 4 * lane + 256 * j;
+                const f32x4 gg = *(const f32x4*)(p.norm1_g + col), sc = *(const f32x4*)(mod + (size_t)b * MODW + DM + col);
+                gs[j] = gg * (sc + 1.0f); }
+            for (int r = 0; r < 32; r += 4) {
+                const size_t row = (size_t)rb * 32 + r;
+                const f32x4* xr = (const f32x4*)(p.x + row * DM) + lane;
+                f32x4 v[4][4];
+#pragma unroll
+                for (int q = 0; q < 4; ++q)
+#pragma unroll
+                    for (int j = 0; j < 4; ++j) v[q][j] = xr[256 * q + 64 * j];
+#pragma unroll
+                for (int q = 0; q < 4; ++q) { float sq = 0.f;
+#pragma unroll
+                    for (int j = 0; j < 4; ++j) sq += (v[q][j][0] * v[q][j][0] + v[q][j][1] * v[q][j][1]) + (v[q][j][2] * v[q][j][2] + v[q][j][3] * v[q][j][3]);
+                    sq = wave_sum(sq);
+                    if (lane < 16) rowss[(row + q) * 16 + lane] = (lane == 0) ? sq : 0.f;
+                    u32x2* o8 = (u32x2*)(H + (row + q) * DM) + lane; h16x4* x8 = (h16x4*)((_Float16*)(p.ws + WS_X16) + (row + q) * DM) + lane;
+#pragma unroll
+                    for (int j = 0; j < 4; ++j) { const f32x4 y = v[q][j] * gs[j]; u32x2 w; w.x = pk2(y[0], y[1]); w.y = pk2(y[2], y[3]); o8[64 * j] = w; x8[64 * j] = __builtin_convertvector(v[q][j], h16x4); } }
+            }
         }
     }
 }
@@ -343,8 +485,7 @@
 DI void phase_prep(const Params& p, int l, LAS unsigned char* lds) {
     const int tid = opq(threadIdx.x), lane = tid & 63, wave = tid >> 6, G = gridDim.x;
     const bf16_t* Z = (const bf16_t*)(p.ws + WS_Z);
-    bf16_t* MIX = (bf16_t*)(p.ws + WS_MIX); bf16_t* QH = (bf16_t*)(p.ws + WS_QH); bf16_t* KH = (bf16_t*)(p.ws + WS_KH);
-    const float* rc = (const float*)(p.ws + WS_ROPE); const float* rs = rc + SEQ * 32;
+    bf16_t* MIX = (bf16_t*)(p.ws + WS_MIX);
     LAS float* U = (LAS float*)lds;
     LAS float* CV = (LAS float*)(lds + 65536);
     const int cch = tid & 255, th = tid >> 8;
@@ -357,29 +498,29 @@
     f32x4 wb[3];
 #pragma unroll
     for (int j = 0; j < 3; ++j) wb[j] = *(const f32x4*)(p.conv_b_w + ((size_t)l * 3 + j) * 256 + 4 * lane);
-    const int sub = lane & 7, d0 = sub * 8, dp = d0 ^ 32;
-    float gq[8], gk[8], gqp[8], gkp[8];
-#pragma unroll
-    for (int i = 0; i < 8; ++i) { gq[i] = p.q_norm_g[l * 64 + d0 + i]; gk[i] = p.k_norm_g[l * 64 + d0 + i]; gqp[i] = p.q_norm_g[l * 64 + dp + i]; gkp[i] = p.k_norm_g[l * 64 + dp + i]; }
-    const float qscale = LOG2E * 0.125f;
-    const float sgn = (sub < 4) ? -1.f : 1.f;
 
     for (int it = blockIdx.x; it < MTOK / 32; it += G) {
         const int b = it >> 6, t0 = (it & 63) * 32;
         const size_t tokbase = (size_t)b * SEQ;
-        for (int ci = tid; ci < 62 * 32; ci += 512) {
-            const int row = ci >> 5, ch8 = ci & 31, tok = t0 - 15 + row;
-            f32x4 o0 = {0.f, 0.f, 0.f, 0.f}, o1 = o0;
-            if (tok >= 0 && tok < SEQ) {
-                const bf16_t* zp = Z + (tokbase + tok) * INW + ch8 * 8;
-                const u32x4 v = *(const u32x4*)zp, gt = *(const u32x4*)(zp + 256);
+        u32x4 av[4], ag[4];
+#pragma unroll
+        for (int k4 = 0; k4 < 4; ++k4) { const int ci = tid + 512 * k4, row = ci >> 5, ch8 = ci & 31, tok = t0 - 15 + row;
+            av[k4] = (u32x4){0u, 0u, 0u, 0u}; ag[k4] = av[k4];
+            if (ci < 62 * 32 && tok >= 0 && tok < SEQ) { const bf16_t* zp = Z + (tokbase + tok) * INW + ch8 * 8; av[k4] = *(const u32x4*)zp; ag[k4] = *(const u32x4*)(zp + 256); } }
+        const int tw = t0 + wave * 4;
+        u32x2 bcg[6], bhv[6], bbg[4];
+#pragma unroll
+        for (int r = 0; r < 6; ++r) { const int tok = tw - 1 + r; bcg[r] = (u32x2){0u, 0u}; bhv[r] = bcg[r];
+            if (tok >= 0 && tok < SEQ) { const bf16_t* zp = Z + (tokbase + tok) * INW + 512 + 4 * lane; bcg[r] = *(const u32x2*)(zp + 256); bhv[r] = *(const u32x2*)(zp + 512);
+                if (r >= 1 && r <= 4) bbg[r - 1] = *(const u32x2*)zp; } }
+#pragma unroll
+        for (int k4 = 0; k4 < 4; ++k4) { const int ci = tid + 512 * k4, row = ci >> 5, ch8 = ci & 31;
+            if (ci < 62 * 32) { const u32x4 v = av[k4], gt = ag[k4]; f32x4 o0, o1;
                 o0[0] = bf_lo(v.x) * sigmoidf_fast(bf_lo(gt.x)); o0[1] = bf_hi(v.x) * sigmoidf_fast(bf_hi(gt.x));
                 o0[2] = bf_lo(v.y) * sigmoidf_fast(bf_lo(gt.y)); o0[3] = bf_hi(v.y) * sigmoidf_fast(bf_hi(gt.y));
                 o1[0] = bf_lo(v.z) * sigmoidf_fast(bf_lo(gt.z)); o1[1] = bf_hi(v.z) * sigmoidf_fast(bf_hi(gt.z));
                 o1[2] = bf_lo(v.w) * sigmoidf_fast(bf_lo(gt.w)); o1[3] = bf_hi(v.w) * sigmoidf_fast(bf_hi(gt.w));
-            }
-            *(LAS f32x4*)(U + row * 256 + ch8 * 8) = o0; *(LAS f32x4*)(U + row * 256 + ch8 * 8 + 4) = o1;
-        }
+                *(LAS f32x4*)(U + row * 256 + ch8 * 8) = o0; *(LAS f32x4*)(U + row * 256 + ch8 * 8 + 4) = o1; } }
         __syncthreads();
 #pragma unroll 1
         for (int chunk = 0; chunk < 2; ++chunk) {
@@ -405,14 +546,11 @@
             u32x2 w; w.x = pk2(o[0], o[1]); w.y = pk2(o[2], o[3]);
             *(u32x2*)(MIX + (tokbase + t0 + t) * DM + 4 * lane) = w; }
         {
-            const int tw = t0 + wave * 4;
             f32x4 mrow[6], bgv[4];
 #pragma unroll
-            for (int r = 0; r < 6; ++r) { const int tok = tw - 1 + r; mrow[r] = (f32x4){0.f, 0.f, 0.f, 0.f};
-                if (tok >= 0 && tok < SEQ) { const bf16_t* zp = Z + (tokbase + tok) * INW + 512 + 4 * lane;
-                    const u32x2 cg = *(const u32x2*)(zp + 256), hv = *(const u32x2*)(zp + 512);
-                    mrow[r][0] = bf_lo(cg.x) * bf_lo(hv.x); mrow[r][1] = bf_hi(cg.x) * bf_hi(hv.x); mrow[r][2] = bf_lo(cg.y) * bf_lo(hv.y); mrow[r][3] = bf_hi(cg.y) * bf_hi(hv.y);
-                    if (r >= 1 && r <= 4) { const u32x2 bg = *(const u32x2*)zp; bgv[r - 1][0] = bf_lo(bg.x); bgv[r - 1][1] = bf_hi(bg.x); bgv[r - 1][2] = bf_lo(bg.y); bgv[r - 1][3] = bf_hi(bg.y); } } }
+            for (int r = 0; r < 6; ++r) { mrow[r][0] = bf_lo(bcg[r].x) * bf_lo(bhv[r].x); mrow[r][1] = bf_hi(bcg[r].x) * bf_hi(bhv[r].x); mrow[r][2] = bf_lo(bcg[r].y) * bf_lo(bhv[r].y); mrow[r][3] = bf_hi(bcg[r].y) * bf_hi(bhv[r].y); }
+#pragma unroll
+            for (int q = 0; q < 4; ++q) { bgv[q][0] = bf_lo(bbg[q].x); bgv[q][1] = bf_hi(bbg[q].x); bgv[q][2] = bf_lo(bbg[q].y); bgv[q][3] = bf_hi(bbg[q].y); }
 #pragma unroll
             for (int q = 0; q < 4; ++q) {
                 const f32x4 y = bgv[q] * (wb[0] * mrow[q] + wb[1] * mrow[q + 1] + wb[2] * mrow[q + 2]);
@@ -421,38 +559,12 @@
                 u32x2 w; w.x = pk2(o[0], o[1]); w.y = pk2(o[2], o[3]);
                 *(u32x2*)(MIX + (tokbase + tw + q) * DM + 256 + 4 * lane) = w; }
         }
-#pragma unroll 1
-        for (int q = 0; q < 4; ++q) {
-            const int ts = t0 + wave * 4 + q; const size_t tok = tokbase + ts;
-            const f32x4 c0 = *(const f32x4*)(rc + ts * 32 + (sub & 3) * 8), c1 = *(const f32x4*)(rc + ts * 32 + (sub & 3) * 8 + 4);
-            const f32x4 s0 = *(const f32x4*)(rs + ts * 32 + (sub & 3) * 8), s1 = *(const f32x4*)(rs + ts * 32 + (sub & 3) * 8 + 4);
-            const float cs[8] = {c0[0], c0[1], c0[2], c0[3], c1[0], c1[1], c1[2], c1[3]};
-            const float sn[8] = {s0[0], s0[1], s0[2], s0[3], s1[0], s1[1], s1[2], s1[3]};
-#pragma unroll
-            for (int qk = 0; qk < 2; ++qk) {
-                const u32x4 raw = *(const u32x4*)(Z + tok * INW + 1280 + qk * 512 + lane * 8);
-                float t[8] = {bf_lo(raw.x), bf_hi(raw.x), bf_lo(raw.y), bf_hi(raw.y), bf_lo(raw.z), bf_hi(raw.z), bf_lo(raw.w), bf_hi(raw.w)};
-                float ss = 0.f;
-#pragma unroll
-                for (int i = 0; i < 8; ++i) ss += t[i] * t[i];
-                ss += __shfl_xor(ss, 1); ss += __shfl_xor(ss, 2); ss += __shfl_xor(ss, 4);
-                const float rstd = rsqrtf(ss * (1.f / 64.f) + EPS) * (qk == 0 ? qscale : 1.f);
-                float o[8];
-#pragma unroll
-                for (int i = 0; i < 8; ++i) {
-                    const float tp = __shfl_xor(t[i], 4);
-                    const float a = t[i] * rstd * (qk == 0 ? gq[i] : gk[i]), bp = tp * rstd * (qk == 0 ? gqp[i] : gkp[i]);
-                    o[i] = a * cs[i] + sgn * bp * sn[i];
-                }
-                u32x4 w; w.x = pk2(o[0], o[1]); w.y = pk2(o[2], o[3]); w.z = pk2(o[4], o[5]); w.w = pk2(o[6], o[7]);
-                *(u32x4*)((qk == 0 ? QH : KH) + tok * 512 + lane * 8) = w;
-            }
-        }
         __syncthreads();
     }
 }
 
-constexpr int KROW = 272, VROW = 144, KBYTES = 64 * KROW, VBYTES = 128 * VROW, ABUF = KBYTES + VBYTES;
+constexpr int KROW = 272, VROW = 320, KBYTES = 64 * KROW, VBYTES = 64 * VROW, ABUF = KBYTES + VBYTES;
+typedef short s16x4 __attribute__((ext_vector_type(4)));
 #define MFMA32(a, b, c) __builtin_amdgcn_mfma_f32_32x32x16_bf16((a), (b), (c), 0, 0, 0)
 
 DI void phase_attn(const Params& p, int l, float lambda_init, LAS unsigned char* lds) {
@@ -465,66 +577,65 @@
     const float lam = expf(sa) - expf(sb) + lambda_init;
     const float oscale = 1.0f - lambda_init;
     const int kkey = tid >> 3, kch = tid & 7;
-    const int vkp = tid & 31, vec = tid >> 5;
-    const int vk = 2 * vkp, vkq = vk & 15;
-    const int vpos = (vk & ~15) + 8 * ((vkq >> 2) & 1) + (vkq & 3) + 4 * (vkq >> 3);
+    const int vtr = (4 * (lane >> 5) + ((lane >> 2) & 3)) * VROW + (16 * ((lane >> 4) & 1) + 4 * (lane & 3)) * 2;
     const int vcu = (G % 8 == 0) ? ((blockIdx.x & 7) * (G >> 3) + (blockIdx.x >> 3)) : blockIdx.x;
     LAS float* X = (LAS float*)lds + rg * (128 * 32);
 
+    bf16x8 qf[4]; u32x4 krA[2], vrA[2], krB[2], vrB[2];
+#define ATT_ITEM_PTRS(it_) const int qblk = (it_) & 15, head = ((it_) >> 4) & 3, b = (it_) >> 6; const size_t tokb = (size_t)b * SEQ; \
+        const size_t qtok = tokb + qblk * 128 + rg * 32 + r; \
+        const bf16_t* kg = KH + (tokb + kkey) * 512 + head * 128 + kch * 16; const bf16_t* vg = Z + (tokb + kkey) * INW + 2304 + head * 128 + kch * 16;
+#define ATT_LOAD(KR, VR, t_) do { const bf16_t* kg2_ = kg + (size_t)(t_) * 64 * 512; const bf16_t* vg2_ = vg + (size_t)(t_) * 64 * INW; \
+            KR[0] = *(const u32x4*)kg2_; KR[1] = *(const u32x4*)(kg2_ + 8); VR[0] = *(const u32x4*)vg2_; VR[1] = *(const u32x4*)(vg2_ + 8); } while (0)
+#define ATT_ITEM_PREFETCH() do { ATT_LOAD(krA, vrA, 0); ATT_LOAD(krB, vrB, 1); \
+            _Pragma("unroll") for (int kk = 0; kk < 4; ++kk) qf[kk] = *(const bf16x8*)(QH + qtok * 512 + head * 128 + hf * 64 + kk * 16 + h * 8); } while (0)
+    if (vcu < NB * 4 * 16) { ATT_ITEM_PTRS(vcu); ATT_ITEM_PREFETCH(); }
     for (int it = vcu; it < NB * 4 * 16; it += G) {
-        const int qblk = it & 15, head = (it >> 4) & 3, b = it >> 6;
-        const size_t tokb = (size_t)b * SEQ;
-        const size_t qtok = tokb + qblk * 128 + rg * 32 + r;
-        bf16x8 qf[4];
-#pragma unroll
-        for (int kk = 0; kk < 4; ++kk) qf[kk] = *(const bf16x8*)(QH + qtok * 512 + head * 128 + hf * 64 + kk * 16 + h * 8);
+        ATT_ITEM_PTRS(it);
         f32x16 o[4];
 #pragma unroll
         for (int eb = 0; eb < 4; ++eb)
 #pragma unroll
             for (int i = 0; i < 16; ++i) o[eb][i] = 0.f;
         float lsum = 0.f;
-        const bf16_t* kg = KH + (tokb + kkey) * 512 + head * 128 + kch * 16;
-        const bf16_t* vg = Z + (tokb + vk) * INW + 2304 + head * 128 + vec * 8;
-        u32x4 kr0 = *(const u32x4*)kg, kr1 = *(const u32x4*)(kg + 8);
-        u32x4 vr0 = *(const u32x4*)vg, vr1 = *(const u32x4*)(vg + INW);
-#define ATT_WRITE(buf) do { LAS unsigned char* kb_ = lds + (buf) * ABUF; LAS unsigned char* vb_ = kb_ + KBYTES; \
-            *(LAS u32x4*)(kb_ + kkey * KROW + kch * 32) = kr0; *(LAS u32x4*)(kb_ + kkey * KROW + kch * 32 + 16) = kr1; \
-            _Pragma("unroll") for (int i_ = 0; i_ < 4; ++i_) { \
-                *(LAS unsigned*)(vb_ + (vec * 8 + 2 * i_) * VROW + vpos * 2) = (vr0[i_] & 0xffffu) | (vr1[i_] << 16); \
-                *(LAS unsigned*)(vb_ + (vec * 8 + 2 * i_ + 1) * VROW + vpos * 2) = (vr0[i_] >> 16) | (vr1[i_] & 0xffff0000u); } } while (0)
-        ATT_WRITE(0);
+#define ATT_WRITE(KR, VR, buf) do { LAS unsigned char* kb_ = lds + (buf) * ABUF; LAS unsigned char* vb_ = kb_ + KBYTES; \
+            *(LAS u32x4*)(kb_ + kkey * KROW + kch * 32) = KR[0]; *(LAS u32x4*)(kb_ + kkey * KROW + kch * 32 + 16) = KR[1]; \
+            *(LAS u32x4*)(vb_ + kkey * VROW + kch * 32) = VR[0]; *(LAS u32x4*)(vb_ + kkey * VROW + kch * 32 + 16) = VR[1]; } while (0)
+#define ATT_COMPUTE(buf) do { const LAS unsigned char* kb = lds + (buf) * ABUF; LAS unsigned char* vb = lds + (buf) * ABUF + KBYTES; \
+            _Pragma("unroll") for (int kbk = 0; kbk < 2; ++kbk) { \
+                f32x16 s; \
+                _Pragma("unroll") for (int i = 0; i < 16; ++i) s[i] = 0.f; \
+                _Pragma("unroll") for (int kk = 0; kk < 4; ++kk) { const bf16x8 a = *(const LAS bf16x8*)(kb + (kbk * 32 + r) * KROW + hf * 128 + kk * 32 + h * 16); s = MFMA32(a, qf[kk], s); } \
+                float ls = 0.f; \
+                _Pragma("unroll") for (int i = 0; i < 16; ++i) { s[i] = __builtin_amdgcn_exp2f(s[i]); ls += s[i]; } \
+                lsum += ls; \
+                bf16x8 pf[2]; \
+                _Pragma("unroll") for (int st = 0; st < 2; ++st) { u32x4 w; w.x = pk2(s[8 * st], s[8 * st + 1]); w.y = pk2(s[8 * st + 2], s[8 * st + 3]); w.z = pk2(s[8 * st + 4], s[8 * st + 5]); w.w = pk2(s[8 * st + 6], s[8 * st + 7]); \
+                    pf[st] = __builtin_bit_cast(bf16x8, w); } \
+                _Pragma("unroll") for (int st = 0; st < 2; ++st) \
+                    _Pragma("unroll") for (int eb = 0; eb < 4; ++eb) { \
+                        const s16x4 vlo = __builtin_amdgcn_ds_read_tr16_b64_v4i16((LAS s16x4*)(vb + vtr + (kbk * 32 + st * 16) * VROW + eb * 64)); \
+                        const s16x4 vhi = __builtin_amdgcn_ds_read_tr16_b64_v4i16((LAS s16x4*)(vb + vtr + (kbk * 32 + st * 16 + 8) * VROW + eb * 64)); \
+                        const bf16x8 vf = __builtin_shufflevector(vlo, vhi, 0, 1, 2, 3, 4, 5, 6, 7); \
+                        o[eb] = MFMA32(vf, pf[st], o[eb]); } \
+            } } while (0)
+        ATT_WRITE(krA, vrA, 0);
+        ATT_LOAD(krA, vrA, 2);
         __syncthreads();
 #pragma unroll 1
-        for (int t = 0; t < SEQ / 64; ++t) {
-            const bool more = (t + 1 < SEQ / 64);
-            if (more) { const bf16_t* kg2 = kg + (size_t)(t + 1) * 64 * 512; const bf16_t* vg2 = vg + (size_t)(t + 1) * 64 * INW;
-                kr0 = *(const u32x4*)kg2; kr1 = *(const u32x4*)(kg2 + 8); vr0 = *(const u32x4*)vg2; vr1 = *(const u32x4*)(vg2 + INW); }
-            const LAS unsigned char* kb = lds + (t & 1) * ABUF; const LAS unsigned char* vb = kb + KBYTES;
-#pragma unroll
-            for (int kbk = 0; kbk < 2; ++kbk) {
-                f32x16 s;
-#pragma unroll
-                for (int i = 0; i < 16; ++i) s[i] = 0.f;
-#pragma unroll
-                for (int kk = 0; kk < 4; ++kk) { const bf16x8 a = *(const LAS bf16x8*)(kb + (kbk * 32 + r) * KROW + hf * 128 + kk * 32 + h * 16); s = MFMA32(a, qf[kk], s); }
-                float ls = 0.f;
-#pragma unroll
-                for (int i = 0; i < 16; ++i) { s[i] = __builtin_amdgcn_exp2f(s[i]); ls += s[i]; }
-                lsum += ls;
-                bf16x8 pf[2];
-#pragma unroll
-                for (int st = 0; st < 2; ++st) { u32x4 w; w.x = pk2(s[8 * st], s[8 * st + 1]); w.y = pk2(s[8 * st + 2], s[8 * st + 3]); w.z = pk2(s[8 * st + 4], s[8 * st + 5]); w.w = pk2(s[8 * st + 6], s[8 * st + 7]);
-                    pf[st] = __builtin_bit_cast(bf16x8, w); }
-#pragma unroll
-                for (int st = 0; st < 2; ++st)
-#pragma unroll
-                    for (int eb = 0; eb < 4; ++eb) { const bf16x8 vf = *(const LAS bf16x8*)(vb + (eb * 32 + r) * VROW + (kbk * 2 + st) * 32 + h * 16);
-                        o[eb] = MFMA32(vf, pf[st], o[eb]); }
-            }
-            if (more) ATT_WRITE((t + 1) & 1);
+        for (int t = 0; t < SEQ / 64; t += 2) {
+            ATT_COMPUTE(0);
+            ATT_WRITE(krB, vrB, 1);
+            if (t + 3 < SEQ / 64) ATT_LOAD(krB, vrB, t + 3);
             __syncthreads();
-        }
+            ATT_COMPUTE(1);
+            if (t + 2 < SEQ / 64) { ATT_WRITE(krA, vrA, 0);
+                if (t + 4 < SEQ / 64) ATT_LOAD(krA, vrA, t + 4); }
+            __syncthreads();
+        }
+#undef ATT_COMPUTE
+        bf16_t* orow = MIX + qtok * DM + 512 + head * 128;
+        if (it + G < NB * 4 * 16) { ATT_ITEM_PTRS(it + G); ATT_ITEM_PREFETCH(); }
         const float lt = lsum + __shfl_xor(lsum, 32);
         if (hf == 1) {
             const float sc1 = lam / lt;
@@ -543,7 +654,6 @@
                 for (int i = 0; i < 16; ++i) { const float v = o[eb][i] * i0 - X[(eb * 32 + (i & 3) + 8 * (i >> 2) + 4 * h) * 32 + r]; o[eb][i] = v; ss += v * v; }
             ss += __shfl_xor(ss, 32);
             const float rn = rsqrtf(ss * (1.f / 128.f) + EPS) * oscale;
-            bf16_t* orow = MIX + qtok * DM + 512 + head * 128;
 #pragma unroll
             for (int eb = 0; eb < 4; ++eb)
 #pragma unroll
@@ -555,6 +665,9 @@
         __syncthreads();
     }
 #undef ATT_WRITE
+#undef ATT_LOAD
+#undef ATT_ITEM_PTRS
+#undef ATT_ITEM_PREFETCH
 }
 
 #define XB_TMO      128
@@ -629,32 +742,30 @@
     if (threadIdx.x < 4) bst[threadIdx.x] = 0u;
     __syncthreads();
     const XcdBarrier xb = xcd_barrier_post((unsigned*)(p.ws + WS_BAR), bst);
+    float* rowss = (float*)(p.ws + WS_ROWSS);
+    if (p.ph_hi < 0) grid.sync();
     for (int ph = p.ph_lo; ph < p.ph_hi; ++ph) {
-        if (ph > p.ph_lo) { if (ph == p.ph_lo + 1) grid.sync(); else xcd_barrier(xb); }
+        if (ph > p.ph_lo) xcd_barrier(xb);
         if (ph == 0) { phase0(p, lds); continue; }
-        const int l = (ph - 1) >> 3, sub = (ph - 1) & 7;
-#ifdef PROBE_SUB
-        for (int rep = 0; rep < ((sub == PROBE_SUB) ? 2 : 1); ++rep) { if (rep) xcd_barrier(xb);
-#endif
+        if (ph == 1) { phase_pre(p); continue; }
+        const int l = (ph - 2) / 5, s5 = (ph - 2) % 5, sub = s5 + (s5 >= 2 ? 1 : 0);
         const float* modl = mod + (size_t)l * NB * MODW;
-        const float* xcur = (l == 0) ? p.x : p.out;
-        if (sub == 0) { phase_norm(xcur, p.norm1_g + l * DM, modl, 0, DM, H); }
-        else if (sub == 1) { pg8::StaticOrder S; S.init(MTOK, INW, G, c); pg8::Gemm g{H, (const bf16_t*)(p.ws + WS_WT_IN) + (size_t)l * INW * DM, MTOK, INW, DM};
-            pg8::EpiZ E{Zb, INW}; pg8::gemm_phase(lds, g, S, E); }
-        else if (sub == 2) { phase_prep(p, l, lds); }
-        else if (sub == 3) { const float lambda_init = 0.8f - 0.6f * expf(-0.3f * (float)l); phase_attn(p, l, lambda_init, lds); }
-        else if (sub == 4 || sub == 7) {
+        float* rs1 = rowss + (size_t)(2 * l) * MTOK * 16; float* rs2 = rs1 + (size_t)MTOK * 16;
+        const float* gml = (const float*)(p.ws + WS_GM) + (size_t)l * 2 * NB * DM;
+        if (sub == 0) { pg8::StaticOrder S; S.init(MTOK, INW, G, c); pg8::Gemm g{H, (const bf16_t*)(p.ws + WS_WT_IN) + (size_t)l * INW * DM, MTOK, INW, DM};
+            pg8::EpiZ E{Zb, INW, rs1, (const float*)(p.ws + WS_SHW_IN) + (size_t)l * NB * INW, (bf16_t*)(p.ws + WS_QH), (bf16_t*)(p.ws + WS_KH), p.q_norm_g + l * 64, p.k_norm_g + l * 64, (const float*)(p.ws + WS_ROPE), (const float*)(p.ws + WS_ROPE) + SEQ * 32}; pg8::gemm_phase(lds, g, S, E); }
+        else if (sub == 1) { phase_prep(p, l, lds); const float lambda_init = 0.8f - 0.6f * expf(-0.3f * (float)l); phase_attn(p, l, lambda_init, lds); }
+        else if (sub == 3 || sub == 5) {
             pg8::StaticOrder S; S.init(MTOK, DM, G, c);
             pg8::Gemm g; pg8::EpiRes E;
-            if (sub == 4) { g = pg8::Gemm{MIX, (const bf16_t*)(p.ws + WS_WT_OUT) + (size_t)l * DM * DM, MTOK, DM, DM}; E = pg8::EpiRes{xcur, p.out, modl + 2 * DM}; }
-            else { g = pg8::Gemm{Zb, (const bf16_t*)(p.ws + WS_WT_DN) + (size_t)l * DM * DFF, MTOK, DM, DFF}; E = pg8::EpiRes{p.out, p.out, modl + 5 * DM}; }
+            _Float16* X16 = (_Float16*)(p.ws + WS_X16);
+            if (sub == 3) { g = pg8::Gemm{MIX, (const bf16_t*)(p.ws + WS_WT_OUT) + (size_t)l * DM * DM, MTOK, DM, DM}; E = pg8::EpiRes{X16, X16, nullptr, modl + 2 * DM, gml + NB * DM, H, rs2}; }
+            else { const bool lastl = (l == NL - 1);
+                g = pg8::Gemm{Zb, (const bf16_t*)(p.ws + WS_WT_DN) + (size_t)l * DM * DFF, MTOK, DM, DFF};
+                E = pg8::EpiRes{X16, X16, lastl ? p.out : nullptr, modl + 5 * DM, lastl ? nullptr : gml + 2 * NB * DM, H, lastl ? nullptr : rs1 + (size_t)2 * MTOK * 16}; }
             pg8::gemm_phase(lds, g, S, E); }
-        else if (sub == 5) { phase_norm(p.out, p.norm2_g + l * DM, modl, 3 * DM, 4 * DM, H); }
         else { pg8::StaticOrder S; S.init(MTOK, GU, G, c); pg8::Gemm g{H, (const bf16_t*)(p.ws + WS_WT_GU) + (size_t)l * GU * DM, MTOK, GU, DM};
-            pg8::EpiSwiGLU E{Zb}; pg8::gemm_phase(lds, g, S, E); }
-#ifdef PROBE_SUB
-        }
-#endif
+            pg8::EpiSwiGLU E{Zb, rs2, (const float*)(p.ws + WS_SHW_GU) + (size_t)l * NB * GU}; pg8::gemm_phase(lds, g, S, E); }
     }
 }
 
```

Measured after the change: 9.981 ms. 6.4% less time.
